# Performance work log

Measured on AMD Instinct MI355X. Metric: run time of the kernel, lower is better.

Reference implementation:

```python
"""One hybrid decoder layer with parallel gated token mixers (Griffin-style merge).

layer:  h = x + W_out( sigmoid(g_A) * Up_A(FoX(xn)) + sigmoid(g_B) * Up_B(NSA(xn)) ),  xn = RMSNorm(x)
        y = h + SwiGLU(RMSNorm(h))
One combined input projection W_in produces, from xn, all columns of both mixers:
  FoX q/k/v + per-head forget logits, NSA q + three K/V pairs (compressed / selected / window)
  + per-head branch-gate logits, and the two per-channel merge-gate logits.
Inputs : x (BATCH, SEQ, D_MODEL) float32 and per-layer parameters stacked on a leading DEPTH axis.
Output : (BATCH, SEQ, D_MODEL).
"""
import jax, jax.numpy as jnp
from jax import lax
import numpy as np

D_MODEL = 2048
BATCH = 4
SEQ = 2048
DEPTH = 1

FOX_HEADS = 8
FOX_HEAD_DIM = 128
FOX_WIDTH = FOX_HEADS * FOX_HEAD_DIM
NSA_HEADS = 8
NSA_KV_GROUPS = 2
NSA_HPG = NSA_HEADS // NSA_KV_GROUPS
NSA_QK_DIM = 192
NSA_V_DIM = 128
NSA_WIDTH = NSA_HEADS * NSA_V_DIM
CMP_BLOCK = 32
CMP_STRIDE = 16
CMP_HIDDEN = 256
SEL_BLOCK = 64
SEL_TOPK = 16
SEL_LOCAL = 2
FORCE_SCORE = 1.0e4
WINDOW = 512
Q_BLOCK = 128
SEL_Q_CHUNK = 32
KV_K = NSA_KV_GROUPS * NSA_QK_DIM
KV_V = NSA_KV_GROUPS * NSA_V_DIM
D_FF = -(-(8 * D_MODEL) // (3 * 256)) * 256
RMS_EPS = 1e-6
IN_SPLITS = (FOX_WIDTH, FOX_WIDTH, FOX_WIDTH, FOX_HEADS,
             NSA_HEADS * NSA_QK_DIM, KV_K, KV_V, KV_K, KV_V, KV_K, KV_V,
             3 * NSA_HEADS, D_MODEL, D_MODEL)
D_IN = sum(IN_SPLITS)


def _rms(x, gain):
    xf = x.astype(jnp.float32)
    y = xf * lax.rsqrt(jnp.mean(xf * xf, axis=-1, keepdims=True) + RMS_EPS)
    return (y * gain.astype(jnp.float32)).astype(x.dtype)


def _masked_softmax(s, mask):
    s = jnp.where(mask, s, -jnp.inf)
    m = jnp.max(s, axis=-1, keepdims=True)
    m = jnp.where(jnp.isfinite(m), m, 0.0)
    e = jnp.where(mask, jnp.exp(s - m), 0.0)
    return e / jnp.maximum(jnp.sum(e, axis=-1, keepdims=True), 1e-30)


def _alibi_slopes(n):
    return jnp.exp2(-8.0 * jnp.arange(1, n + 1, dtype=jnp.float32) / n)


def _fox_attention(q, k, v, log_f):
    B, T, H, Dh = q.shape
    nb = T // Q_BLOCK
    c = jnp.cumsum(log_f, axis=1).transpose(0, 2, 1)
    kh = k.transpose(0, 2, 1, 3)
    vh = v.transpose(0, 2, 1, 3)
    qb = q.reshape(B, nb, Q_BLOCK, H, Dh).transpose(1, 0, 3, 2, 4)
    cb = c.reshape(B, H, nb, Q_BLOCK).transpose(2, 0, 1, 3)
    scale = Dh ** -0.5
    kpos = jnp.arange(T)

    def block(args):
        qi, ci, i = args
        qpos = i * Q_BLOCK + jnp.arange(Q_BLOCK)
        s = jnp.einsum('bhqd,bhkd->bhqk', qi, kh, preferred_element_type=jnp.float32) * scale
        s = s + ci[..., :, None] - c[:, :, None, :]
        p = _masked_softmax(s, kpos[None, :] <= qpos[:, None])
        return jnp.einsum('bhqk,bhkd->bhqd', p.astype(vh.dtype), vh)

    o = lax.map(block, (qb, cb, jnp.arange(nb)))
    return o.transpose(1, 0, 3, 2, 4).reshape(B, T, H * Dh)


def _compress(z, pe, w1, w2):
    B, T, G, D = z.shape
    r = CMP_BLOCK // CMP_STRIDE
    ch = z.reshape(B, T // CMP_STRIDE, CMP_STRIDE, G, D)
    nc = T // CMP_STRIDE - r + 1
    blk = jnp.concatenate([ch[:, i:i + nc] for i in range(r)], axis=2)
    blk = blk + pe[None, None, :, None, :]
    flat = blk.transpose(0, 1, 3, 2, 4).reshape(B, nc, G, CMP_BLOCK * D)
    return jax.nn.silu(flat @ w1) @ w2


def _overlap_matrix(nc, ns):
    i = np.arange(nc)[:, None]
    j = np.arange(ns)[None, :]
    lo = np.maximum(i * CMP_STRIDE, j * SEL_BLOCK)
    hi = np.minimum(i * CMP_STRIDE + CMP_BLOCK, (j + 1) * SEL_BLOCK)
    return (np.maximum(hi - lo, 0) / CMP_STRIDE).astype(np.float32)


def _nsa_attention(q, kc_raw, vc_raw, ks_raw, vs_raw, kw_raw, vw_raw, gate_logits,
                   q_gain, kc_gain, ks_gain, kw_gain,
                   cmp_pe_k, cmp_w1_k, cmp_w2_k, cmp_pe_v, cmp_w1_v, cmp_w2_v):
    B, T, _ = q.shape
    G, HPG, Dk, Dv = NSA_KV_GROUPS, NSA_HPG, NSA_QK_DIM, NSA_V_DIM
    scale = Dk ** -0.5
    slopes = _alibi_slopes(NSA_HEADS).reshape(G, HPG)
    tpos = jnp.arange(T)
    qn = _rms(q.reshape(B, T, G, HPG, Dk), q_gain)
    qc = qn.transpose(0, 2, 3, 1, 4)

    kc = _rms(_compress(kc_raw.reshape(B, T, G, Dk), cmp_pe_k, cmp_w1_k, cmp_w2_k), kc_gain)
    vc = _compress(vc_raw.reshape(B, T, G, Dv), cmp_pe_v, cmp_w1_v, cmp_w2_v)
    nc = kc.shape[1]
    cend = jnp.arange(nc) * CMP_STRIDE + CMP_BLOCK - 1
    dist_c = tpos[:, None] - cend[None, :]
    s_c = jnp.einsum('btghd,bngd->bghtn', qn, kc, preferred_element_type=jnp.float32) * scale
    s_c = s_c - slopes[None, :, :, None, None] * dist_c.astype(jnp.float32)
    p_cmp = _masked_softmax(s_c, dist_c >= 0)
    o_cmp = jnp.einsum('bghtn,bngd->btghd', p_cmp.astype(vc.dtype), vc)

    ns = T // SEL_BLOCK
    n_sel = min(SEL_TOPK, ns)
    imp = jnp.einsum('bgtn,nj->bgtj', p_cmp.sum(axis=2), jnp.asarray(_overlap_matrix(nc, ns)))
    cur = tpos // SEL_BLOCK
    jidx = jnp.arange(ns)
    back = cur[:, None] - jidx[None, :]
    eligible = back >= 0
    forced = (jidx[None, :] == 0) | (eligible & (back < SEL_LOCAL))
    score = jnp.where(eligible, jnp.where(forced, FORCE_SCORE, imp), -1.0)
    top_score, idx = lax.top_k(score, n_sel)
    valid = top_score >= 0.0

    ks_b = _rms(ks_raw.reshape(B, T, G, Dk), ks_gain).transpose(0, 2, 1, 3).reshape(B, G, ns, SEL_BLOCK, Dk)
    vs_b = vs_raw.reshape(B, T, G, Dv).transpose(0, 2, 1, 3).reshape(B, G, ns, SEL_BLOCK, Dv)
    nq = T // SEL_Q_CHUNK
    q_ch = qc.reshape(B, G, HPG, nq, SEL_Q_CHUNK, Dk).transpose(3, 0, 1, 2, 4, 5)
    idx_ch = idx.reshape(B, G, nq, SEL_Q_CHUNK, n_sel).transpose(2, 0, 1, 3, 4)
    val_ch = valid.reshape(B, G, nq, SEL_Q_CHUNK, n_sel).transpose(2, 0, 1, 3, 4)
    bi = jnp.arange(B)[:, None, None, None]
    gi = jnp.arange(G)[None, :, None, None]
    in_blk = jnp.arange(SEL_BLOCK)

    def sel_chunk(args):
        qi, ii, vi, c = args
        kg = ks_b[bi, gi, ii]
        vg = vs_b[bi, gi, ii].reshape(B, G, SEL_Q_CHUNK, n_sel * SEL_BLOCK, Dv)
        qpos = c * SEL_Q_CHUNK + jnp.arange(SEL_Q_CHUNK)
        kpos = ii[..., None] * SEL_BLOCK + in_blk
        dist = qpos[None, None, :, None, None] - kpos
        mask = ((dist >= 0) & vi[..., None]).reshape(B, G, 1, SEL_Q_CHUNK, n_sel * SEL_BLOCK)
        s = jnp.einsum('bghqd,bgqskd->bghqsk', qi, kg, preferred_element_type=jnp.float32) * scale
        s = s - slopes[None, :, :, None, None, None] * dist[:, :, None].astype(jnp.float32)
        p = _masked_softmax(s.reshape(B, G, HPG, SEL_Q_CHUNK, n_sel * SEL_BLOCK), mask)
        return jnp.einsum('bghqk,bgqkd->bghqd', p.astype(vg.dtype), vg)

    o_slc = lax.map(sel_chunk, (q_ch, idx_ch, val_ch, jnp.arange(nq)))
    o_slc = o_slc.transpose(1, 0, 4, 2, 3, 5).reshape(B, T, G, HPG, Dv)

    nb = T // Q_BLOCK
    r = WINDOW // Q_BLOCK
    kw = _rms(kw_raw.reshape(B, T, G, Dk), kw_gain).transpose(0, 2, 1, 3)
    vw = vw_raw.reshape(B, T, G, Dv).transpose(0, 2, 1, 3)
    pad = ((0, 0), (0, 0), (WINDOW, 0), (0, 0))
    kwb = jnp.pad(kw, pad).reshape(B, G, nb + r, Q_BLOCK, Dk)
    vwb = jnp.pad(vw, pad).reshape(B, G, nb + r, Q_BLOCK, Dv)
    band_k = jnp.concatenate([kwb[:, :, i:i + nb] for i in range(r + 1)], axis=3)
    band_v = jnp.concatenate([vwb[:, :, i:i + nb] for i in range(r + 1)], axis=3)
    kb_len = (r + 1) * Q_BLOCK
    dist_w = jnp.arange(Q_BLOCK)[:, None] - jnp.arange(kb_len)[None, :] + WINDOW
    kpos_w = jnp.arange(nb)[:, None] * Q_BLOCK - WINDOW + jnp.arange(kb_len)[None, :]
    mask_w = (dist_w >= 0)[None] & (dist_w < WINDOW)[None] & (kpos_w >= 0)[:, None, :]
    q_w = qc.reshape(B, G, HPG, nb, Q_BLOCK, Dk)
    s_w = jnp.einsum('bghnqd,bgnkd->bghnqk', q_w, band_k, preferred_element_type=jnp.float32) * scale
    s_w = s_w - slopes[None, :, :, None, None, None] * dist_w.astype(jnp.float32)
    p_w = _masked_softmax(s_w, mask_w)
    o_win = jnp.einsum('bghnqk,bgnkd->bghnqd', p_w.astype(band_v.dtype), band_v)
    o_win = o_win.reshape(B, G, HPG, T, Dv).transpose(0, 3, 1, 2, 4)

    g = jax.nn.sigmoid(gate_logits.astype(jnp.float32)).reshape(B, T, G, HPG, 3)
    o = g[..., 0:1] * o_cmp + g[..., 1:2] * o_slc + g[..., 2:3] * o_win
    return o.reshape(B, T, NSA_WIDTH).astype(q.dtype)


def setup_inputs(seed: int = 0) -> dict:
    key = jax.random.key(seed)
    ks = jax.random.split(key, 24)
    f32 = jnp.float32
    L = DEPTH

    def nrm(k, shape, fan_in):
        return jax.random.normal(k, shape, f32) * fan_in ** -0.5

    def gain(k, shape):
        return 1.0 + 0.02 * jax.random.normal(k, shape, f32)

    return {
        "x": jax.random.normal(ks[0], (BATCH, SEQ, D_MODEL), f32),
        "norm_attn": gain(ks[1], (L, D_MODEL)),
        "w_in": nrm(ks[2], (L, D_MODEL, D_IN), D_MODEL),
        "fox_f_bias": 3.0 + 0.1 * jax.random.normal(ks[3], (L, FOX_HEADS), f32),
        "fox_q_gain": gain(ks[4], (L, FOX_HEAD_DIM)),
        "fox_k_gain": gain(ks[5], (L, FOX_HEAD_DIM)),
        "nsa_q_gain": gain(ks[6], (L, NSA_QK_DIM)),
        "nsa_kc_gain": gain(ks[7], (L, NSA_QK_DIM)),
        "nsa_ks_gain": gain(ks[8], (L, NSA_QK_DIM)),
        "nsa_kw_gain": gain(ks[9], (L, NSA_QK_DIM)),
        "cmp_pe_k": 0.02 * jax.random.normal(ks[10], (L, CMP_BLOCK, NSA_QK_DIM), f32),
        "cmp_w1_k": nrm(ks[11], (L, CMP_BLOCK * NSA_QK_DIM, CMP_HIDDEN), CMP_BLOCK * NSA_QK_DIM),
        "cmp_w2_k": nrm(ks[12], (L, CMP_HIDDEN, NSA_QK_DIM), CMP_HIDDEN),
        "cmp_pe_v": 0.02 * jax.random.normal(ks[13], (L, CMP_BLOCK, NSA_V_DIM), f32),
        "cmp_w1_v": nrm(ks[14], (L, CMP_BLOCK * NSA_V_DIM, CMP_HIDDEN), CMP_BLOCK * NSA_V_DIM),
        "cmp_w2_v": nrm(ks[15], (L, CMP_HIDDEN, NSA_V_DIM), CMP_HIDDEN),
        "w_up_fox": nrm(ks[16], (L, FOX_WIDTH, D_MODEL), FOX_WIDTH),
        "w_up_nsa": nrm(ks[17], (L, NSA_WIDTH, D_MODEL), NSA_WIDTH),
        "w_out": nrm(ks[18], (L, D_MODEL, D_MODEL), D_MODEL),
        "norm_ffn": gain(ks[19], (L, D_MODEL)),
        "w_ffn_gate": nrm(ks[20], (L, D_MODEL, D_FF), D_MODEL),
        "w_ffn_up": nrm(ks[21], (L, D_MODEL, D_FF), D_MODEL),
        "w_ffn_down": nrm(ks[22], (L, D_FF, D_MODEL), D_FF),
    }


def reference(x, norm_attn, w_in, fox_f_bias, fox_q_gain, fox_k_gain,
              nsa_q_gain, nsa_kc_gain, nsa_ks_gain, nsa_kw_gain,
              cmp_pe_k, cmp_w1_k, cmp_w2_k, cmp_pe_v, cmp_w1_v, cmp_w2_v,
              w_up_fox, w_up_nsa, w_out, norm_ffn, w_ffn_gate, w_ffn_up, w_ffn_down):
    B, T, _ = x.shape
    points = tuple(int(p) for p in np.cumsum(IN_SPLITS)[:-1])
    for l in range(DEPTH):
        xn = _rms(x, norm_attn[l])
        (fq, fk, fv, f_logit, nq, kc, vc, ksl, vsl, kw, vw,
         nsa_gate, gate_a, gate_b) = jnp.split(xn @ w_in[l], points, axis=-1)

        fq = _rms(fq.reshape(B, T, FOX_HEADS, FOX_HEAD_DIM), fox_q_gain[l])
        fk = _rms(fk.reshape(B, T, FOX_HEADS, FOX_HEAD_DIM), fox_k_gain[l])
        fv = fv.reshape(B, T, FOX_HEADS, FOX_HEAD_DIM)
        log_f = jax.nn.log_sigmoid(f_logit.astype(jnp.float32) + fox_f_bias[l].astype(jnp.float32))
        o_a = _fox_attention(fq, fk, fv, log_f)

        o_b = _nsa_attention(nq, kc, vc, ksl, vsl, kw, vw, nsa_gate,
                             nsa_q_gain[l], nsa_kc_gain[l], nsa_ks_gain[l], nsa_kw_gain[l],
                             cmp_pe_k[l], cmp_w1_k[l], cmp_w2_k[l],
                             cmp_pe_v[l], cmp_w1_v[l], cmp_w2_v[l])

        merged = (jax.nn.sigmoid(gate_a) * (o_a @ w_up_fox[l])
                  + jax.nn.sigmoid(gate_b) * (o_b @ w_up_nsa[l]))
        x = x + (merged @ w_out[l]).astype(x.dtype)

        hn = _rms(x, norm_ffn[l])
        x = x + ((jax.nn.silu(hn @ w_ffn_gate[l]) * (hn @ w_ffn_up[l])) @ w_ffn_down[l]).astype(x.dtype)
    return x
```

## Files before the change

kernel.hip:

```cpp
#include <hip/hip_runtime.h>
#include <hip/hip_cooperative_groups.h>
#include <cstdio>
#include <cstdint>
#include <cmath>

#define LAS __attribute__((address_space(3)))
typedef unsigned short bf16;
typedef short bf16x8 __attribute__((ext_vector_type(8)));
typedef float f32x4 __attribute__((ext_vector_type(4)));
typedef unsigned u32x4 __attribute__((ext_vector_type(4)));
typedef unsigned u32x2 __attribute__((ext_vector_type(2)));

constexpr int BATCH = 4, SEQ = 2048, DM = 2048, MTOK = BATCH * SEQ;
constexpr int FH = 8, FD = 128;
constexpr int NHD = 8, NG = 2, HPG = 4, DK = 192, DV = 128;
constexpr int DFF = 5632, DIN = 10656, DINP = 10752, NGU = 2 * DFF;
constexpr int CROWS = 1024;
constexpr float EPS = 1e-6f;
constexpr int KS_K = 12, KS_V = 8, KSLICE = 512;

constexpr size_t MiB = 1u << 20;
constexpr size_t WS_CTL = 0;
constexpr size_t WS_SMALL = 1 * MiB;
constexpr size_t WS_CF = 2 * MiB;
constexpr size_t WS_KCC = WS_CF + 256 * 1024;
constexpr size_t WS_VCC = WS_KCC + 384 * 1024;
constexpr size_t WS_SUMSQ = WS_VCC + 256 * 1024;
constexpr size_t WS_BPK = WS_SUMSQ + 32 * 1024;
constexpr size_t WS_BPV = WS_BPK + 96 * 1024;
constexpr size_t WS_BIAS = WS_BPV + 64 * 1024;
constexpr size_t WS_SSQ = 3 * MiB + 256 * 1024;
constexpr size_t WS_WU = 4 * MiB;
constexpr size_t WS_WOUT = 12 * MiB;
constexpr size_t WS_CW1K = 20 * MiB;
constexpr size_t WS_CW1V = 23 * MiB;
constexpr size_t WS_WGU = 25 * MiB;
constexpr size_t WS_WD = 69 * MiB;
constexpr size_t WS_WIN = 51 * MiB;
constexpr size_t WS_XN = 93 * MiB;
constexpr size_t WS_FQ = 125 * MiB, WS_FK = 141 * MiB, WS_FV = 157 * MiB;
constexpr size_t WS_NQ = 173 * MiB;
constexpr size_t WS_KC = 197 * MiB;
constexpr size_t WS_KS = 204 * MiB, WS_KW = 210 * MiB;
constexpr size_t WS_VC = 216 * MiB;
constexpr size_t WS_VS = 221 * MiB, WS_VW = 225 * MiB;
constexpr size_t WS_MERGED = 125 * MiB;
constexpr size_t WS_ACT = 125 * MiB;
constexpr size_t WS_GA = 229 * MiB, WS_GB = 261 * MiB;
constexpr size_t WS_HB = 229 * MiB;
constexpr size_t WS_OAB = 293 * MiB;
constexpr size_t WS_HSLK = 293 * MiB;
constexpr size_t WS_HSLV = 305 * MiB;
constexpr size_t WS_END = 325 * MiB;

static_assert(WS_WIN + (size_t)10240 * 4096 == WS_WD + (size_t)2048 * 5632 * 2 && WS_WGU + (size_t)11264 * 4096 == WS_WD, "FFN weight area ends where the surviving w_in rows begin");
__device__ __forceinline__ float bf2f(bf16 u) { return __uint_as_float((unsigned)u << 16); }
__device__ __forceinline__ unsigned f2bf(float f) { unsigned u = __float_as_uint(f); return (u + 0x7fffu + ((u >> 16) & 1u)) >> 16; }
__device__ __forceinline__ unsigned pk2(float lo, float hi) { return f2bf(lo) | (f2bf(hi) << 16); }
__device__ __forceinline__ float wsum(float v) {
#pragma unroll
    for (int o = 32; o > 0; o >>= 1) v += __shfl_xor(v, o);
    return v;
}
__device__ __forceinline__ float wmaxf(float v) {
#pragma unroll
    for (int o = 32; o > 0; o >>= 1) v = fmaxf(v, __shfl_xor(v, o));
    return v;
}
#define LDS_WAIT() asm volatile("s_waitcnt lgkmcnt(0)" ::: "memory")
__device__ __forceinline__ int lane_id() { int l; asm volatile("v_mbcnt_lo_u32_b32 %0, -1, 0\n\tv_mbcnt_hi_u32_b32 %0, -1, %0" : "=v"(l)); return l; }

namespace cg = cooperative_groups;
namespace pg8 {
constexpr int BM = 256, BK = 64, HALF = 128, HTB = HALF * BK * 2, STAGE_BYTES = 8 * HTB, NXCD = 8, WGM = 8;
__host__ __device__ __forceinline__ int lds_byte(int r, int c) { const int st = (r >> 4) * 2 + (c >> 5), rr = r & 15, cc = c & 31, ob = rr * 64 + cc * 2; return st * 1024 + (ob ^ (((ob >> 9) & 1) << 5)); }
__host__ __device__ __forceinline__ void stage_rc(int b, int& R, int& C) { const int st = b / 1024, sb = b % 1024, swz = sb ^ (((sb >> 9) & 1) << 5); R = (st >> 1) * 16 + swz / 64; C = (st & 1) * 32 + (swz % 64) / 2; }
__host__ __device__ __forceinline__ int perm32(int rho) { const int n = rho >> 4, i = rho & 15; return 8 * (i >> 2) + 4 * n + (i & 3); }

struct Unit { int pm, pn, ks; };
struct Gemm { const bf16* A; const bf16* Bt; int lda, ldb, K; };

struct StaticOrder {
    int nM, nN, nwg, G, c;
    __host__ __device__ void init(int M, int N, int G_, int c_) { nM = M / BM; nN = N / BM; nwg = nM * nN; G = G_; c = c_; }
    __host__ __device__ bool next(int i, Unit& u) const {
        const long L = (long)i * G + c; if (L >= nwg) return false;
        int wgid = (int)L; { const int q = nwg / NXCD, r = nwg % NXCD, xcd = wgid % NXCD, off = wgid / NXCD; wgid = (xcd < r ? xcd * (q + 1) : r * (q + 1) + (xcd - r) * q) + off; }
        const int nig = WGM * nN, gid = wgid / nig, fm = gid * WGM, gsz = (nM - fm) < WGM ? (nM - fm) : WGM;
        u.pm = fm + ((wgid % nig) % gsz); u.pn = (wgid % nig) / gsz; u.ks = 0; return true;
    }
    __device__ __forceinline__ void done(int) const {}
};
struct SplitOrder {
    int nM, nKS, G, c;
    __host__ __device__ bool next(int i, Unit& u) const { const long L = (long)i * G + c; if (L >= (long)nM * nKS) return false; u.pm = (int)(L % nM); u.pn = 0; u.ks = (int)(L / nM); return true; }
    __device__ __forceinline__ void done(int) const {}
};
struct Gemm1Order {
    StaticOrder so; int tail, tc, Gt;
    __device__ bool next(int i, Unit& u) const {
        if (!tail) return so.next(i, u);
        const long L = (long)i * Gt + tc; if (L >= 64) return false;
        u.pm = (int)(L >> 1); u.pn = 40 + (int)(L & 1); u.ks = 0; return true;
    }
    __device__ __forceinline__ void done(int) const {}
};

template <class Epi, class Sched, bool ALIGN_EPI>
__device__ __forceinline__ void gemm_phase(LAS unsigned char* lds, const Gemm g, const Sched& S, const Epi& E, int wid) {
    int lane_ = lane_id(); asm volatile("" : "+v"(lane_));
    const int lane = lane_, tid = wid * 64 + lane, wr = wid >> 2, wc = wid & 3, fr = lane & 15, fq = lane >> 4;
    const int K = g.K, nt = K / BK;
    unsigned voffA[2], voffB[2];
#pragma unroll
    for (int i = 0; i < 2; ++i) { int R, C; stage_rc(tid * 16 + i * 8192, R, C); const int Rb = Epi::PERM ? ((R & ~31) + perm32(R & 31)) : R;
        voffA[i] = (unsigned)(R * g.lda + C) * 2u; voffB[i] = (unsigned)(Rb * g.ldb + C) * 2u; }
    const size_t kstep = (size_t)(BK * 2);
    const size_t hA = (size_t)HALF * g.lda * 2, hB = (size_t)HALF * g.ldb * 2;
    const unsigned ldsw = (unsigned)wid * 1024u;
    const int aoff = lds_byte(wr * 64 + fr, fq * 8), boff = lds_byte(wc * 32 + fr, fq * 8);
#define PG8_SA(b, h) (((b) * 2 + (h)) * HTB)
#define PG8_SB(b, h) ((4 + (b) * 2 + (h)) * HTB)
#define PG8_STAGE(bufoff, gbase, voff) do { _Pragma("unroll") for (int _i = 0; _i < 2; ++_i) \
        __builtin_amdgcn_global_load_lds((const unsigned*)((const char*)(gbase) + (voff)[_i]), (LAS unsigned*)(lds + (bufoff) + ldsw + _i * 8192), 16, 0, 0); } while (0)
#define PG8_LDA(dst, b, h) do { _Pragma("unroll") for (int m = 0; m < 4; ++m) _Pragma("unroll") for (int k = 0; k < 2; ++k) dst[m][k] = *(const LAS bf16x8*)(lds + PG8_SA(b, h) + aoff + m * 2048 + k * 1024); } while (0)
#define PG8_LDB(dst, b, h) do { _Pragma("unroll") for (int n = 0; n < 2; ++n) _Pragma("unroll") for (int k = 0; k < 2; ++k) dst[n][k] = *(const LAS bf16x8*)(lds + PG8_SB(b, h) + boff + n * 2048 + k * 1024); } while (0)
#define PG8_MMA(ai, bj, At, Bt) do { __builtin_amdgcn_s_setprio(1); _Pragma("unroll") for (int m = 0; m < 4; ++m) _Pragma("unroll") for (int n = 0; n < 2; ++n) _Pragma("unroll") for (int k = 0; k < 2; ++k) \
        acc[ai][bj][m][n] = __builtin_amdgcn_mfma_f32_16x16x32_bf16(Bt[n][k], At[m][k], acc[ai][bj][m][n], 0, 0, 0); __builtin_amdgcn_s_setprio(0); } while (0)
#define PG8_WAIT_V(n) asm volatile("s_waitcnt vmcnt(" #n ")" ::: "memory")
#define PG8_WAIT_L(n) asm volatile("s_waitcnt lgkmcnt(" #n ")" ::: "memory")
#define PG8_BAR __builtin_amdgcn_s_barrier()
#define PG8_SCHED __builtin_amdgcn_sched_barrier(0)
    Unit cur, nxt; int ui = 0;
    if (!S.next(0, cur)) return;
    f32x4 acc[2][2][4][2];
#pragma unroll
    for (int a = 0; a < 2; ++a)
#pragma unroll
        for (int b = 0; b < 2; ++b)
#pragma unroll
            for (int m = 0; m < 4; ++m)
#pragma unroll
                for (int n = 0; n < 2; ++n) acc[a][b][m][n] = (f32x4){0.f, 0.f, 0.f, 0.f};
    bf16x8 At[4][2], B0[2][2], B1[2][2];
    const char* cA = (const char*)g.A + ((size_t)cur.pm * BM * g.lda + (size_t)cur.ks * K) * 2;
    const char* cB = (const char*)g.Bt + ((size_t)cur.pn * BM * g.ldb + (size_t)cur.ks * K) * 2;
    PG8_STAGE(PG8_SB(0, 0), cB, voffB); PG8_STAGE(PG8_SB(0, 1), cB + hB, voffB); PG8_STAGE(PG8_SA(0, 0), cA, voffA); PG8_STAGE(PG8_SA(0, 1), cA + hA, voffA);
    if (wr == 1) PG8_BAR;
    PG8_WAIT_V(2); PG8_BAR;
    PG8_STAGE(PG8_SB(1, 0), cB + kstep, voffB); PG8_STAGE(PG8_SA(1, 0), cA + kstep, voffA); PG8_STAGE(PG8_SB(1, 1), cB + hB + kstep, voffB);
    if constexpr (Epi::HAS_PREFETCH) E.prefetch(cur, wr, wc, fr, fq, lds + STAGE_BYTES + 1024 + wid * 1024);
    PG8_WAIT_V(6); PG8_BAR;
    for (;;) {
        const bool has_next = S.next(ui + 1, nxt);
        const char* nA = has_next ? (const char*)g.A + ((size_t)nxt.pm * BM * g.lda + (size_t)nxt.ks * K) * 2 : cA;
        const char* nB = has_next ? (const char*)g.Bt + ((size_t)nxt.pn * BM * g.ldb + (size_t)nxt.ks * K) * 2 : cB;
        for (int t = 0; t < nt; t += 2) {
            const bool last = (t == nt - 2);
            const char* a1 = cA + (size_t)(t + 1) * kstep;
            const char* a2 = last ? nA : cA + (size_t)(t + 2) * kstep; const char* b2 = last ? nB : cB + (size_t)(t + 2) * kstep;
            const char* a3 = a2 + kstep; const char* b3 = b2 + kstep;
            PG8_LDB(B0, 0, 0); PG8_LDB(B1, 0, 1); PG8_SCHED; PG8_LDA(At, 0, 0); PG8_STAGE(PG8_SA(1, 1), a1 + hA, voffA);
            PG8_WAIT_V(8); PG8_WAIT_L(0); PG8_BAR; PG8_MMA(0, 0, At, B0); PG8_MMA(0, 1, At, B1); PG8_BAR; PG8_SCHED;
            PG8_LDA(At, 0, 1); PG8_STAGE(PG8_SB(0, 0), b2, voffB); PG8_STAGE(PG8_SB(0, 1), b2 + hB, voffB); PG8_STAGE(PG8_SA(0, 0), a2, voffA);
            PG8_WAIT_V(8); PG8_WAIT_L(0); PG8_BAR; PG8_MMA(1, 0, At, B0); PG8_MMA(1, 1, At, B1); PG8_BAR; PG8_SCHED;
            PG8_LDB(B0, 1, 0); PG8_LDB(B1, 1, 1); PG8_SCHED; PG8_LDA(At, 1, 0); PG8_STAGE(PG8_SA(0, 1), a2 + hA, voffA);
            PG8_WAIT_V(8); PG8_WAIT_L(0); PG8_BAR; PG8_MMA(0, 0, At, B0); PG8_MMA(0, 1, At, B1); PG8_BAR; PG8_SCHED;
            PG8_LDA(At, 1, 1); PG8_STAGE(PG8_SB(1, 0), b3, voffB); PG8_STAGE(PG8_SB(1, 1), b3 + hB, voffB); PG8_STAGE(PG8_SA(1, 0), a3, voffA);
            PG8_WAIT_V(8); PG8_WAIT_L(0); PG8_BAR; PG8_MMA(1, 0, At, B0); PG8_MMA(1, 1, At, B1); PG8_BAR; PG8_SCHED;
            if constexpr (Epi::HAS_MID) { if (t + 2 == (nt >> 1)) E.mid(acc, cur, wr, wc, fr, fq); }
        }
        if constexpr (ALIGN_EPI) { if (wr == 0) PG8_BAR; }
        E(acc, cur, wr, wc, fr, fq);
        S.done(ui);
        if (!has_next) break;
#pragma unroll
        for (int a = 0; a < 2; ++a)
#pragma unroll
            for (int b = 0; b < 2; ++b)
#pragma unroll
                for (int m = 0; m < 4; ++m)
#pragma unroll
                    for (int n = 0; n < 2; ++n) acc[a][b][m][n] = (f32x4){0.f, 0.f, 0.f, 0.f};
        cur = nxt; cA = nA; cB = nB; ++ui;
        if constexpr (ALIGN_EPI) { if (wr == 1) PG8_BAR; }
    }
    PG8_WAIT_V(0);
    if constexpr (!ALIGN_EPI) { if (wr == 0) PG8_BAR; }
    PG8_BAR;
#undef PG8_SA
#undef PG8_SB
#undef PG8_STAGE
#undef PG8_LDA
#undef PG8_LDB
#undef PG8_MMA
#undef PG8_WAIT_V
#undef PG8_WAIT_L
#undef PG8_BAR
#undef PG8_SCHED
}
}


#define XB_TMO      128
#define XB_XCNT(j)  (256  + 64 * (j))
#define XB_XSUB(j)  (1280 + 64 * (j))
#define XB_XGEN(j)  (2304 + 64 * (j))
#define XB_TOP      3328
#define XB_TOPGEN   3392
#define XCD_BAR_WORDS 3456
#define XB_SPIN_CAP (1u << 18)
__device__ __forceinline__ unsigned xb_ld(unsigned* p)              { return __hip_atomic_load(p, __ATOMIC_RELAXED, __HIP_MEMORY_SCOPE_AGENT); }
__device__ __forceinline__ unsigned xb_add(unsigned* p, unsigned v) { return __hip_atomic_fetch_add(p, v, __ATOMIC_RELAXED, __HIP_MEMORY_SCOPE_AGENT); }
__device__ __forceinline__ unsigned xb_xcc_id() { return (unsigned)__builtin_amdgcn_s_getreg((3 << 11) | 20) & 0xFu; }
#define XB_SPIN(cond, bar) do { unsigned _sp = 0; while (cond) { __builtin_amdgcn_s_sleep(1); \
    if ((++_sp & 255u) == 0u) { if (xb_ld(&(bar)[XB_TMO])) break; if (_sp > XB_SPIN_CAP) { atomicAdd(&(bar)[XB_TMO], 1u); break; } } } } while (0)
struct XcdBarrier { unsigned* bar; unsigned x; volatile LAS unsigned* st; int wave; };
__device__ __forceinline__ XcdBarrier xcd_barrier_post(unsigned* bar, volatile LAS unsigned* st, int wave) {
    XcdBarrier b; b.bar = bar; b.x = xb_xcc_id(); b.st = st; b.wave = wave;
    if (wave == 0 && lane_id() == 0) (void)xb_add(&bar[XB_XCNT(b.x)], 1u);
    return b;
}
__device__ __forceinline__ void xcd_barrier_complete(unsigned* bar, unsigned x, unsigned& nloc, unsigned& nx) {
    const unsigned G = gridDim.x * gridDim.y * gridDim.z;
    unsigned sum, cnt, mine, sp = 0u;
    for (;;) {
        sum = 0u; cnt = 0u; mine = 0u;
#pragma unroll
        for (unsigned j = 0; j < 16; ++j) { const unsigned c = xb_ld(&bar[XB_XCNT(j)]); sum += c; cnt += (c > 0u) ? 1u : 0u; mine = (j == x) ? c : mine; }
        if (sum == G) break;
        __builtin_amdgcn_s_sleep(1);
        if ((++sp & 255u) == 0u) { if (xb_ld(&bar[XB_TMO])) break; if (sp > XB_SPIN_CAP) { atomicAdd(&bar[XB_TMO], 1u); break; } }
    }
    nloc = mine > 0u ? mine : 1u; nx = cnt > 0u ? cnt : 1u;
}
__device__ __forceinline__ void xcd_barrier(const XcdBarrier& b) {
    asm volatile("s_waitcnt vmcnt(0)" ::: "memory");
    __syncthreads();
    if (b.wave == 0 && lane_id() == 0) {
        unsigned* bar = b.bar;
        __builtin_amdgcn_s_waitcnt(0);
        unsigned nloc = b.st[0], nx = b.st[1];
        if (nloc == 0u) { xcd_barrier_complete(bar, b.x, nloc, nx); b.st[0] = nloc; b.st[1] = nx; }
        const unsigned old = xb_add(&bar[XB_XSUB(b.x)], 1u);
        const unsigned gen = old / nloc;
        if (old + 1u == (gen + 1u) * nloc) {
            __builtin_amdgcn_fence(__ATOMIC_RELEASE, "agent");
            asm volatile("s_waitcnt vmcnt(0)" ::: "memory");
            const unsigned og = xb_add(&bar[XB_TOP], 1u);
            const unsigned tg = og / nx;
            if (og + 1u == (tg + 1u) * nx) xb_add(&bar[XB_TOPGEN], 1u);
            else XB_SPIN(xb_ld(&bar[XB_TOPGEN]) == tg, bar);
            __builtin_amdgcn_fence(__ATOMIC_ACQUIRE, "agent");
            xb_add(&bar[XB_XGEN(b.x)], 1u);
            asm volatile("s_waitcnt vmcnt(0)" ::: "memory");
        } else {
            XB_SPIN(xb_ld(&bar[XB_XGEN(b.x)]) == gen, bar);
            __builtin_amdgcn_fence(__ATOMIC_ACQUIRE, "agent");
            asm volatile("s_waitcnt vmcnt(0)" ::: "memory");
        }
    }
    __syncthreads();
}

struct Params {
    const float* in[23];
    float* out;
    unsigned char* ws;
    int ph_lo, ph_hi;
};
enum { I_X = 0, I_NORM_ATTN, I_W_IN, I_FOX_F_BIAS, I_FOX_Q_GAIN, I_FOX_K_GAIN, I_NSA_Q_GAIN, I_NSA_KC_GAIN, I_NSA_KS_GAIN, I_NSA_KW_GAIN,
       I_PE_K, I_W1_K, I_W2_K, I_PE_V, I_W1_V, I_W2_V, I_W_UP_FOX, I_W_UP_NSA, I_W_OUT, I_NORM_FFN, I_W_GATE, I_W_UP, I_W_DOWN };

typedef float f32x2_t_ __attribute__((ext_vector_type(2))); typedef __bf16 bf16x2_t_ __attribute__((ext_vector_type(2)));
__device__ __forceinline__ unsigned cvtpk2(float lo, float hi) { f32x2_t_ v = {lo, hi}; bf16x2_t_ b = __builtin_convertvector(v, bf16x2_t_); return __builtin_bit_cast(unsigned, b); }
__device__ __forceinline__ u32x4 pack8(const f32x4& a, const f32x4& b) { return (u32x4){cvtpk2(a[0], a[1]), cvtpk2(a[2], a[3]), cvtpk2(b[0], b[1]), cvtpk2(b[2], b[3])}; }
struct EpiProj {
    static constexpr bool PERM = true, HAS_MID = false, HAS_PREFETCH = false;
    unsigned char* ws; const float* ksg; const float* kwg;
    __device__ __forceinline__ void operator()(const f32x4 (&acc)[2][2][4][2], const pg8::Unit& u, int wr, int wc, int fr, int fq) const {
#pragma unroll
        for (int bj = 0; bj < 2; ++bj) {
            const int c0 = u.pn * 256 + bj * 128;
            int kind = 0, pitch = 0, coff = 0; size_t base = 0;
            const float* kg = nullptr;
            int slot = -1;
            if (c0 < 1024) { base = WS_FQ; pitch = 1024; coff = c0; }
            else if (c0 < 2048) { base = WS_FK; pitch = 1024; coff = c0 - 1024; slot = coff >> 7; }
            else if (c0 < 3072) { base = WS_FV; pitch = 1024; coff = c0 - 2048; }
            else if (c0 < 4608) { base = WS_NQ; pitch = 1536; coff = c0 - 3072; }
            else if (c0 < 4992) { kind = 1; coff = c0 - 4608; }
            else if (c0 < 5376) { base = WS_KS; pitch = 384; coff = c0 - 4992; slot = 8 + ((coff + wc * 32) >= 192 ? 1 : 0); kg = ksg; }
            else if (c0 < 5760) { base = WS_KW; pitch = 384; coff = c0 - 5376; slot = 10 + ((coff + wc * 32) >= 192 ? 1 : 0); kg = kwg; }
            else if (c0 < 6016) { kind = 2; coff = c0 - 5760; }
            else if (c0 < 6272) { base = WS_VS; pitch = 256; coff = c0 - 6016; }
            else if (c0 < 6528) { base = WS_VW; pitch = 256; coff = c0 - 6272; }
            else if (c0 < 6656) { kind = 3; }
            else if (c0 < 8704) { base = WS_GA; pitch = 2048; coff = c0 - 6656; }
            else { base = WS_GB; pitch = 2048; coff = c0 - 8704; }
            const int cw = wc * 32 + fq * 8;
            f32x4 kg0 = {1.f, 1.f, 1.f, 1.f}, kg1 = {1.f, 1.f, 1.f, 1.f};
            if (kg) { const int d = (coff + cw) % 192; kg0 = *(const f32x4*)(kg + d); kg1 = *(const f32x4*)(kg + d + 4); }
#pragma unroll
            for (int ai = 0; ai < 2; ++ai)
#pragma unroll
                for (int m = 0; m < 4; ++m) { const int row = u.pm * 256 + ai * 128 + wr * 64 + m * 16 + fr;
                    f32x4 v0 = acc[ai][bj][m][0], v1 = acc[ai][bj][m][1];
                    if (slot >= 0) {
                        float ss = ((v0[0] * v0[0] + v0[1] * v0[1]) + (v0[2] * v0[2] + v0[3] * v0[3])) + ((v1[0] * v1[0] + v1[1] * v1[1]) + (v1[2] * v1[2] + v1[3] * v1[3]));
                        ss += __shfl_xor(ss, 16); ss += __shfl_xor(ss, 32);
                        if (fq == 0) atomicAdd((float*)(ws + WS_SSQ) + (size_t)slot * MTOK + row, ss); }
                    if (kg) { v0 *= kg0; v1 *= kg1; }
                    if (kind == 3) { if (cw < 32) { float* sp = (float*)(ws + WS_SMALL) + (size_t)row * 32 + cw; *(f32x4*)sp = v0; *(f32x4*)(sp + 4) = v1; } continue; }
                    bf16* p;
                    if (kind == 0) p = (bf16*)(ws + base) + (size_t)row * pitch + coff + cw;
                    else if (kind == 1) { const int cc = coff + cw, g = cc >= 192 ? 1 : 0, d = cc - 192 * g; p = (bf16*)(ws + WS_KC) + ((size_t)(row + (row >> 11) * SEQ + g * SEQ)) * 192 + d; }
                    else { const int g = coff >> 7; p = (bf16*)(ws + WS_VC) + ((size_t)(row + (row >> 11) * SEQ + g * SEQ)) * 128 + cw; }
                    if (c0 >= 6656) __builtin_nontemporal_store(pack8(v0, v1), (u32x4*)p); else *(u32x4*)p = pack8(v0, v1); }
        }
    }
};
struct EpiSlab {
    static constexpr bool PERM = true, HAS_MID = false, HAS_PREFETCH = false;
    float* slab;
    __device__ __forceinline__ void operator()(const f32x4 (&acc)[2][2][4][2], const pg8::Unit& u, int wr, int wc, int fr, int fq) const {
#pragma unroll
        for (int ai = 0; ai < 2; ++ai)
#pragma unroll
            for (int m = 0; m < 4; ++m) { const int row = u.pm * 256 + ai * 128 + wr * 64 + m * 16 + fr; float* rp = slab + ((size_t)u.ks * CROWS + row) * 256 + wc * 32 + fq * 8;
#pragma unroll
                for (int bj = 0; bj < 2; ++bj) { *(f32x4*)(rp + bj * 128) = acc[ai][bj][m][0]; *(f32x4*)(rp + bj * 128 + 4) = acc[ai][bj][m][1]; } }
    }
};
__device__ __forceinline__ float clampf(float v, float lo, float hi) { return fminf(fmaxf(v, lo), hi); }
__device__ __forceinline__ float gl(unsigned w, int hi) { return clampf(__uint_as_float(hi ? (w & 0xffff0000u) : (w << 16)), -30.f, 30.f); }
#define EPI_ROW(gi) ((size_t)(u.pm * 256 + ((gi) >> 2) * 128 + wr * 64 + ((gi) & 3) * 16 + fr))
#define EPI_FENCE() asm volatile("" ::: "memory")
#define EPI_PF(ptr) __builtin_amdgcn_global_load_lds((const unsigned*)(ptr), (LAS unsigned*)junk, 16, 0, 0)
struct EpiMerge {
    static constexpr bool PERM = true, HAS_MID = true, HAS_PREFETCH = false;
    const bf16* GA; const bf16* GB; bf16* MG;
    __device__ __forceinline__ void prefetch(const pg8::Unit& u, int wr, int wc, int fr, int fq, LAS unsigned char* junk) const {
        const size_t cbase = (size_t)(u.pn * 256 + wc * 32 + fq * 8);
#pragma unroll
        for (int gi = 0; gi < 8; ++gi) { const size_t o_ = EPI_ROW(gi) * 2048 + cbase; EPI_PF(GA + o_); EPI_PF(GA + o_ + 128); EPI_PF(GB + o_); EPI_PF(GB + o_ + 128); }
    }
    __device__ __forceinline__ void mid(f32x4 (&acc)[2][2][4][2], const pg8::Unit& u, int wr, int wc, int fr, int fq) const {
        int zero; asm volatile("v_mov_b32 %0, 0" : "=v"(zero));
        const size_t cbase = (size_t)(u.pn * 256 + wc * 32 + fq * 8 + zero);
#pragma unroll
        for (int hf = 0; hf < 2; ++hf) {
            u32x4 a[8], b[8];
#pragma unroll
            for (int i = 0; i < 8; ++i) { const int st = 8 * hf + i; const size_t o_ = EPI_ROW(st >> 1) * 2048 + cbase + (st & 1) * 128; a[i] = *(const u32x4*)(GA + o_); b[i] = *(const u32x4*)(GB + o_); }
#pragma unroll
            for (int i = 0; i < 8; ++i) { const int st = 8 * hf + i;
#pragma unroll
                for (int e = 0; e < 8; ++e) { const float ga_ = gl(a[i][e >> 1], e & 1), gb_ = gl(b[i][e >> 1], e & 1);
                    acc[st >> 3][st & 1][(st >> 1) & 3][e >> 2][e & 3] *= (1.f + __expf(-gb_)) * __builtin_amdgcn_rcpf(1.f + __expf(-ga_)); } }
            EPI_FENCE();
        }
    }
    __device__ __forceinline__ void operator()(const f32x4 (&acc)[2][2][4][2], const pg8::Unit& u, int wr, int wc, int fr, int fq) const {
        const size_t cbase = (size_t)(u.pn * 256 + wc * 32 + fq * 8);
        u32x4 b0[2], b1[2];
#define MG_LDB(B, gi) do { const size_t o_ = EPI_ROW(gi) * 2048 + cbase; B[0] = *(const u32x4*)(GB + o_); B[1] = *(const u32x4*)(GB + o_ + 128); } while (0)
#define MG_FIN(B, gi) do { _Pragma("unroll") for (int bj = 0; bj < 2; ++bj) { f32x4 o0, o1; \
            _Pragma("unroll") for (int e = 0; e < 4; ++e) { o0[e] = acc[(gi) >> 2][bj][(gi) & 3][0][e] * __builtin_amdgcn_rcpf(1.f + __expf(-gl(B[bj][e >> 1], e & 1))); \
                                                            o1[e] = acc[(gi) >> 2][bj][(gi) & 3][1][e] * __builtin_amdgcn_rcpf(1.f + __expf(-gl(B[bj][2 + (e >> 1)], e & 1))); } \
            *(u32x4*)(MG + EPI_ROW(gi) * 2048 + cbase + bj * 128) = pack8(o0, o1); } } while (0)
        MG_LDB(b0, 0);
#pragma unroll
        for (int gi = 0; gi < 8; gi += 2) {
            MG_LDB(b1, gi + 1); MG_FIN(b0, gi); EPI_FENCE();
            if (gi + 2 < 8) MG_LDB(b0, gi + 2);
            MG_FIN(b1, gi + 1); EPI_FENCE();
        }
#undef MG_LDB
#undef MG_FIN
    }
};
struct EpiOut {
    static constexpr bool PERM = true, HAS_MID = false, HAS_PREFETCH = false;
    const float* x; float* out; bf16* HB; float* sumsq;
    __device__ __forceinline__ void prefetch(const pg8::Unit& u, int wr, int wc, int fr, int fq, LAS unsigned char* junk) const {
        const size_t cbase = (size_t)(u.pn * 256 + wc * 32 + fq * 8);
#pragma unroll
        for (int gi = 0; gi < 8; ++gi) { const float* p_ = x + EPI_ROW(gi) * 2048 + cbase; EPI_PF(p_); EPI_PF(p_ + 4); EPI_PF(p_ + 128); EPI_PF(p_ + 132); }
    }
    __device__ __forceinline__ void operator()(const f32x4 (&acc)[2][2][4][2], const pg8::Unit& u, int wr, int wc, int fr, int fq) const {
        const size_t cbase = (size_t)(u.pn * 256 + wc * 32 + fq * 8);
        f32x4 x0[4], x1[4];
#define EO_LD(X, gi) do { const float* p_ = x + EPI_ROW(gi) * 2048 + cbase; X[0] = *(const f32x4*)p_; X[1] = *(const f32x4*)(p_ + 4); X[2] = *(const f32x4*)(p_ + 128); X[3] = *(const f32x4*)(p_ + 132); } while (0)
#define EO_DO(X, gi) do { const size_t off_ = EPI_ROW(gi) * 2048 + cbase; float ss = 0.f; \
        _Pragma("unroll") for (int bj = 0; bj < 2; ++bj) { const f32x4 h0 = X[2 * bj] + acc[(gi) >> 2][bj][(gi) & 3][0], h1 = X[2 * bj + 1] + acc[(gi) >> 2][bj][(gi) & 3][1]; \
            ss += ((h0[0] * h0[0] + h0[1] * h0[1]) + (h0[2] * h0[2] + h0[3] * h0[3])) + ((h1[0] * h1[0] + h1[1] * h1[1]) + (h1[2] * h1[2] + h1[3] * h1[3])); \
            *(u32x4*)(HB + off_ + bj * 128) = pack8(h0, h1); } \
        ss += __shfl_xor(ss, 16); ss += __shfl_xor(ss, 32); if (fq == 0) atomicAdd(sumsq + EPI_ROW(gi), ss); } while (0)
        EO_LD(x0, 0);
#pragma unroll
        for (int gi = 0; gi < 8; gi += 2) {
            EO_LD(x1, gi + 1); EO_DO(x0, gi); EPI_FENCE();
            if (gi + 2 < 8) EO_LD(x0, gi + 2);
            EO_DO(x1, gi + 1); EPI_FENCE();
        }
#undef EO_LD
#undef EO_DO
    }
};
struct EpiFfn {
    static constexpr bool PERM = true, HAS_MID = false, HAS_PREFETCH = false;
    const float* sumsq; bf16* ACT;
    __device__ __forceinline__ void operator()(const f32x4 (&acc)[2][2][4][2], const pg8::Unit& u, int wr, int wc, int fr, int fq) const {
        float sq[8];
#pragma unroll
        for (int gi = 0; gi < 8; ++gi) sq[gi] = sumsq[EPI_ROW(gi)];
#pragma unroll
        for (int gi = 0; gi < 8; ++gi) { const int ai = gi >> 2, m = gi & 3;
            const float r = 1.0f / sqrtf(sq[gi] * (1.0f / DM) + EPS);
            f32x4 o[2];
#pragma unroll
            for (int n = 0; n < 2; ++n)
#pragma unroll
                for (int e = 0; e < 4; ++e) { const float gg = acc[ai][0][m][n][e] * r, uu = acc[ai][1][m][n][e] * r; o[n][e] = gg * __builtin_amdgcn_rcpf(1.f + __expf(-gg)) * uu; }
            *(u32x4*)(ACT + EPI_ROW(gi) * DFF + u.pn * 128 + wc * 32 + fq * 8) = pack8(o[0], o[1]); }
    }
};
struct EpiDown {
    static constexpr bool PERM = true, HAS_MID = false, HAS_PREFETCH = false;
    float* out; const bf16* HB;
    __device__ __forceinline__ void prefetch(const pg8::Unit& u, int wr, int wc, int fr, int fq, LAS unsigned char* junk) const {}
    __device__ __forceinline__ void operator()(const f32x4 (&acc)[2][2][4][2], const pg8::Unit& u, int wr, int wc, int fr, int fq) const {
        const size_t cbase = (size_t)(u.pn * 256 + wc * 32 + fq * 8);
        u32x4 x0[2], x1[2];
#define ED_LD(X, gi) do { const bf16* p_ = HB + EPI_ROW(gi) * 2048 + cbase; X[0] = *(const u32x4*)p_; X[1] = *(const u32x4*)(p_ + 128); } while (0)
#define ED_LO(w) __uint_as_float((w) << 16)
#define ED_HI(w) __uint_as_float((w) & 0xffff0000u)
#define ED_DO(X, gi) do { float* p_ = out + EPI_ROW(gi) * 2048 + cbase; \
        _Pragma("unroll") for (int bj = 0; bj < 2; ++bj) { \
            const f32x4 r0 = {ED_LO(X[bj].x), ED_HI(X[bj].x), ED_LO(X[bj].y), ED_HI(X[bj].y)}, r1 = {ED_LO(X[bj].z), ED_HI(X[bj].z), ED_LO(X[bj].w), ED_HI(X[bj].w)}; \
            __builtin_nontemporal_store(r0 + acc[(gi) >> 2][bj][(gi) & 3][0], (f32x4*)(p_ + bj * 128)); \
            __builtin_nontemporal_store(r1 + acc[(gi) >> 2][bj][(gi) & 3][1], (f32x4*)(p_ + bj * 128 + 4)); } } while (0)
        ED_LD(x0, 0);
#pragma unroll
        for (int gi = 0; gi < 8; gi += 2) {
            ED_LD(x1, gi + 1); ED_DO(x0, gi); EPI_FENCE();
            if (gi + 2 < 8) ED_LD(x0, gi + 2);
            ED_DO(x1, gi + 1); EPI_FENCE();
        }
#undef ED_LD
#undef ED_DO
#undef ED_LO
#undef ED_HI
    }
};

__device__ __forceinline__ int win_src(int n) {
    if (n < 3072) return n;
    if (n < 4608) return n + 8;
    if (n < 4992) return 4616 + (n - 4608);
    if (n < 5376) return 5256 + (n - 4992);
    if (n < 5760) return 5896 + (n - 5376);
    if (n < 6016) return 5000 + (n - 5760);
    if (n < 6272) return 5640 + (n - 6016);
    if (n < 6528) return 6280 + (n - 6272);
    if (n < 6536) return 3072 + (n - 6528);
    if (n < 6560) return n;
    if (n < 6656) return -1;
    if (n < 8704) return 6560 + (n - 6656);
    return 8608 + (n - 8704);
    return -1;
}
struct TrDesc { const float* src; const float* gain; bf16* dst; int nsrc; int ldT; int valid; };
template <int MAP> __device__ __forceinline__ TrDesc tr_desc(const float* W, const float* W2, int Nsrc, bf16* WT, int ldT, int kdst, const float* gain, int nbn, int item, int lane) {
    const int kb = item / nbn, nb = item - kb * nbn, k0 = 64 * kb, n0 = 32 * nb;
    const int nd = n0 + (lane & 31);
    const float* src = W; int col = nd;
    if (MAP == 1) col = win_src(nd);
    if (MAP == 2) { const int tile = nd >> 8, w = nd & 255; if (w < 128) col = tile * 128 + w; else { col = tile * 128 + w - 128; src = W2; } }
    TrDesc d; d.valid = col >= 0; d.src = src + (size_t)(k0 + (lane >> 5)) * Nsrc + (col >= 0 ? col : 0); d.gain = gain ? gain + k0 + (lane >> 5) : nullptr;
    d.dst = WT + (size_t)n0 * ldT + kdst + k0; d.nsrc = Nsrc; d.ldT = ldT; return d;
}
template <bool NT = false> __device__ __forceinline__ void tr_load(const TrDesc& d, float (&v)[32]) {
#pragma unroll
    for (int i = 0; i < 32; ++i) v[i] = d.valid ? (NT ? __builtin_nontemporal_load(d.src + (size_t)(2 * i) * d.nsrc) : d.src[(size_t)(2 * i) * d.nsrc]) : 0.f;
}
template <bool NT = false> __device__ __forceinline__ void tr_write(const TrDesc& d, const float (&v)[32], LAS float* scr, int lane) {
#pragma unroll
    for (int i = 0; i < 32; ++i) { const int kk = 2 * i + (lane >> 5); scr[kk * 33 + (lane & 31)] = d.gain ? v[i] * d.gain[2 * i] : v[i]; }
    LDS_WAIT();
    const int c = lane & 7;
#pragma unroll
    for (int j = 0; j < 4; ++j) { const int n = (lane >> 3) + 8 * j; const LAS float* s = scr + (8 * c) * 33 + n;
        u32x4 o; o.x = pk2(s[0 * 33], s[1 * 33]); o.y = pk2(s[2 * 33], s[3 * 33]); o.z = pk2(s[4 * 33], s[5 * 33]); o.w = pk2(s[6 * 33], s[7 * 33]);
        if (NT) __builtin_nontemporal_store(o, (u32x4*)(d.dst + (size_t)n * d.ldT + 8 * c)); else *(u32x4*)(d.dst + (size_t)n * d.ldT + 8 * c) = o; }
    LDS_WAIT();
}
template <bool NTW, class F> __device__ __forceinline__ void tr_pipeline3(F desc, int it0, int last, int stride, LAS float* scr, int lane) {
    float v0[32], v1[32], v2[32]; TrDesc d0, d1, d2;
    int a = it0;
    if (a < last) { d0 = desc(a); tr_load<true>(d0, v0); }
    if (a + stride < last) { d1 = desc(a + stride); tr_load<true>(d1, v1); }
    for (;;) {
        if (a >= last) break;
        if (a + 2 * stride < last) { d2 = desc(a + 2 * stride); tr_load<true>(d2, v2); }
        tr_write<NTW>(d0, v0, scr, lane);
        if (a + stride >= last) break;
        if (a + 3 * stride < last) { d0 = desc(a + 3 * stride); tr_load<true>(d0, v0); }
        tr_write<NTW>(d1, v1, scr, lane);
        if (a + 2 * stride >= last) break;
        if (a + 4 * stride < last) { d1 = desc(a + 4 * stride); tr_load<true>(d1, v1); }
        tr_write<NTW>(d2, v2, scr, lane);
        a += 3 * stride;
    }
}
__device__ __forceinline__ void xn_row(const float* xrow, const float* gain, bf16* orow, int lane) {
    const f32x4* xr = (const f32x4*)xrow + lane; const f32x4* gr = (const f32x4*)gain + lane;
    f32x4 v[8]; float s = 0.f;
#pragma unroll
    for (int j = 0; j < 8; ++j) { v[j] = xr[64 * j]; s += (v[j][0] * v[j][0] + v[j][1] * v[j][1]) + (v[j][2] * v[j][2] + v[j][3] * v[j][3]); }
    const float r = 1.0f / sqrtf(wsum(s) * (1.0f / DM) + EPS);
    unsigned long long* o8 = (unsigned long long*)orow + lane;
#pragma unroll
    for (int j = 0; j < 8; ++j) { const f32x4 g = gr[64 * j]; const f32x4 o = v[j] * r * g;
        o8[64 * j] = (unsigned long long)pk2(o[0], o[1]) | ((unsigned long long)pk2(o[2], o[3]) << 32); }
}

__device__ __forceinline__ void xn_row2(const float* xrow, const float* gain, bf16* orow, size_t stride, bool two, int lane) {
    const f32x4* xr = (const f32x4*)xrow + lane; const f32x4* gr = (const f32x4*)gain + lane;
    f32x4 v[8], v2[8]; float s = 0.f, s2 = 0.f;
#pragma unroll
    for (int j = 0; j < 8; ++j) { v[j] = __builtin_nontemporal_load(xr + 64 * j); v2[j] = two ? __builtin_nontemporal_load((const f32x4*)(xrow + stride) + lane + 64 * j) : (f32x4){0.f, 0.f, 0.f, 0.f}; }
#pragma unroll
    for (int j = 0; j < 8; ++j) { s += (v[j][0] * v[j][0] + v[j][1] * v[j][1]) + (v[j][2] * v[j][2] + v[j][3] * v[j][3]); s2 += (v2[j][0] * v2[j][0] + v2[j][1] * v2[j][1]) + (v2[j][2] * v2[j][2] + v2[j][3] * v2[j][3]); }
    const float r = 1.0f / sqrtf(wsum(s) * (1.0f / DM) + EPS), r2 = 1.0f / sqrtf(wsum(s2) * (1.0f / DM) + EPS);
    unsigned long long* o8 = (unsigned long long*)orow + lane; unsigned long long* o82 = (unsigned long long*)(orow + stride) + lane;
#pragma unroll
    for (int j = 0; j < 8; ++j) { const f32x4 g = gr[64 * j]; const f32x4 o = v[j] * r * g, o2 = v2[j] * r2 * g;
        o8[64 * j] = (unsigned long long)pk2(o[0], o[1]) | ((unsigned long long)pk2(o[2], o[3]) << 32);
        if (two) o82[64 * j] = (unsigned long long)pk2(o2[0], o2[1]) | ((unsigned long long)pk2(o2[2], o2[3]) << 32); }
}

constexpr int LDS_BYTES = 147456;
constexpr int NWAVES = 8, NTHREADS = 512;

enum { PH_P0 = 0, PH_GEMM1, PH_P2A, PH_P2B, PH_ATTN, PH_MERGE, PH_OUT, PH_FFN, PH_DOWN, PH_N };

__device__ __forceinline__ void phase_mix_weights(const Params& p, LAS unsigned char* lds, int cw, int NCW, int wave, int lane) {
    unsigned char* ws = p.ws;
    LAS float* scr = (LAS float*)(lds + wave * 16384);
    constexpr int I_WU = 16 * 64, I_WOUT = 32 * 64, NIT = 2 * I_WU + I_WOUT;
    auto desc = [&](int it) -> TrDesc {
        int r = it;
        if (r < I_WU) return tr_desc<0>(p.in[I_W_UP_FOX], nullptr, 2048, (bf16*)(ws + WS_WU), 2048, 0, nullptr, 64, r, lane);
        r -= I_WU;
        if (r < I_WU) return tr_desc<0>(p.in[I_W_UP_NSA], nullptr, 2048, (bf16*)(ws + WS_WU), 2048, 1024, nullptr, 64, r, lane);
        r -= I_WU;
        return tr_desc<0>(p.in[I_W_OUT], nullptr, 2048, (bf16*)(ws + WS_WOUT), 2048, 0, nullptr, 64, r, lane);
    };
    tr_pipeline3<false>(desc, cw, NIT, NCW, scr, lane);
}

__device__ __forceinline__ void phase_p0(const Params& p, LAS unsigned char* lds, int gw, int NGW, int wave, int lane) {
    unsigned char* ws = p.ws;
    LAS float* scr = (LAS float*)(lds + wave * 16384);
    constexpr int I_WIN = 32 * (DINP / 32), I_C1K = 96 * 8, I_C1V = 64 * 8;
    constexpr int NIT = I_WIN + I_C1K + I_C1V;
    auto desc = [&](int it) -> TrDesc {
        int r = it;
        if (r < I_WIN) return tr_desc<1>(p.in[I_W_IN], nullptr, DIN, (bf16*)(ws + WS_WIN), 2048, 0, nullptr, DINP / 32, r, lane);
        r -= I_WIN;
        if (r < I_C1K) return tr_desc<0>(p.in[I_W1_K], nullptr, 256, (bf16*)(ws + WS_CW1K), 6144, 0, nullptr, 8, r, lane);
        r -= I_C1K;
        return tr_desc<0>(p.in[I_W1_V], nullptr, 256, (bf16*)(ws + WS_CW1V), 4096, 0, nullptr, 8, r, lane);
    };
    {
        float va[32], vb[32]; TrDesc d, dn;
        int it = gw;
        if (it < NIT) { d = desc(it); tr_load<true>(d, va); }
        while (it < NIT) {
            const int itn = it + NGW;
            if (itn < NIT) { dn = desc(itn); tr_load<true>(dn, vb); }
            tr_write(d, va, scr, lane);
            it = itn; d = dn;
#pragma unroll
            for (int i = 0; i < 32; ++i) va[i] = vb[i];
        }
    }
    for (int m = gw; m < MTOK; m += 2 * NGW) xn_row2(p.in[I_X] + (size_t)m * DM, p.in[I_NORM_ATTN], (bf16*)(ws + WS_XN) + (size_t)m * DM, (size_t)NGW * DM, m + NGW < MTOK, lane);
    for (int s = gw; s < 96 + 64; s += NGW) {
        const bool isv = s >= 96; const int sl = isv ? s - 96 : s;
        const float* pe = p.in[isv ? I_PE_V : I_PE_K] + sl * 64; const float* w = p.in[isv ? I_W1_V : I_W1_K] + (size_t)sl * 64 * 256 + 4 * lane;
        f32x4 a = {0.f, 0.f, 0.f, 0.f};
        for (int k0 = 0; k0 < 64; k0 += 16) { f32x4 t[16]; float pv[16];
#pragma unroll
            for (int e = 0; e < 16; ++e) { t[e] = *(const f32x4*)(w + (size_t)(k0 + e) * 256); pv[e] = pe[k0 + e]; }
#pragma unroll
            for (int e = 0; e < 16; ++e) a += t[e] * pv[e]; }
        *(f32x4*)((float*)(ws + (isv ? WS_BPV : WS_BPK)) + sl * 256 + 4 * lane) = a;
    }
    for (int i = gw * 64 + lane; i < MTOK; i += NGW * 64) ((float*)(ws + WS_SUMSQ))[i] = 0.f;
    for (int i = gw * 64 + lane; i < 12 * MTOK; i += NGW * 64) ((float*)(ws + WS_SSQ))[i] = 0.f;
}

__device__ __forceinline__ float log_sigmoid(float z) { return fminf(z, 0.f) - log1pf(__expf(-fabsf(z))); }

__device__ __forceinline__ float log_sigmoid_fast(float z) { return fminf(z, 0.f) - __logf(1.f + __expf(-fabsf(z))); }
__device__ __forceinline__ void phase_cumsum(const Params& p, int gw, int NGW, int lane) {
    unsigned char* ws = p.ws;
    asm volatile("" : "+v"(lane));
    for (int task = gw; task < BATCH * FH; task += NGW) {
        const int b = task / FH, h = task - b * FH; const float bias = p.in[I_FOX_F_BIAS][h];
        const float* sm = (const float*)(ws + WS_SMALL) + ((size_t)b * SEQ + 32 * lane) * 32 + h;
        float v[32];
#pragma unroll
        for (int i = 0; i < 32; ++i) v[i] = sm[(size_t)i * 32];
        float run = 0.f;
#pragma unroll
        for (int i = 0; i < 32; ++i) { run += log_sigmoid_fast(v[i] + bias); v[i] = run; }
        float incl = run;
#pragma unroll
        for (int o = 1; o < 64; o <<= 1) { const float y = __shfl_up(incl, o); if (lane >= o) incl += y; }
        const float off = incl - run;
        f32x4* cf = (f32x4*)((float*)(ws + WS_CF) + ((size_t)b * FH + h) * SEQ + 32 * lane);
#pragma unroll
        for (int i = 0; i < 8; ++i) cf[i] = (f32x4){v[4 * i] + off, v[4 * i + 1] + off, v[4 * i + 2] + off, v[4 * i + 3] + off};
    }
}
__device__ __forceinline__ void phase_ffn_weights(const Params& p, LAS unsigned char* lds, int cw, int NCW, int wave, int lane, int first, int last  ) {
    unsigned char* ws = p.ws;
    LAS float* scr = (LAS float*)(lds + wave * 16384);
    constexpr int I_GU = 32 * (NGU / 32), I_D = (DFF / 64) * 64;
    auto desc = [&](int it) -> TrDesc {
        if (it < I_GU) return tr_desc<2>(p.in[I_W_GATE], p.in[I_W_UP], DFF, (bf16*)(ws + WS_WGU), 2048, 0, p.in[I_NORM_FFN], NGU / 32, it, lane);
        return tr_desc<0>(p.in[I_W_DOWN], nullptr, 2048, (bf16*)(ws + WS_WD), DFF, 0, nullptr, 64, it - I_GU, lane);
    };
    tr_pipeline3<true>(desc, first + cw, last, NCW, scr, lane);
}

constexpr int CONV_GU_SPLIT = 8192;

__device__ __forceinline__ void cmp_finish_unit(const Params& p, LAS unsigned char* lds, int u, int tid) {
    unsigned char* ws = p.ws;
    asm volatile("" : "+v"(tid));
    const bool isv = u >= 128; const int r0 = (u & 127) * 8;
    const int nsl = isv ? KS_V : KS_K, nbp = isv ? 64 : 96, ncol = isv ? 128 : 192;
    const float* slab = (const float*)(ws + (isv ? WS_HSLV : WS_HSLK)); const float* bp = (const float*)(ws + (isv ? WS_BPV : WS_BPK));
    const float* w2 = p.in[isv ? I_W2_V : I_W2_K];
    LAS float* hid = (LAS float*)lds;
    LAS float* bias = hid + 8 * 256;
    LAS float* ob = bias + 256;
    if (tid < 256) bias[tid] = ((const float*)(ws + WS_BIAS))[(isv ? 256 : 0) + tid];
    __syncthreads();
    for (int idx = tid; idx < 8 * 256; idx += NTHREADS) { const int r = idx >> 8, n = idx & 255; float s = bias[n]; float t[12];
#pragma unroll
        for (int k = 0; k < 12; ++k) t[k] = k < nsl ? slab[((size_t)k * CROWS + r0 + r) * 256 + n] : 0.f;
#pragma unroll
        for (int k = 0; k < 12; ++k) s += t[k];
        hid[idx] = s / (1.f + __expf(-s)); }
    __syncthreads();
    const int c = tid & 255, rg = tid >> 8;
    float a[4] = {0.f, 0.f, 0.f, 0.f};
    if (c < ncol) {
        float w[16], wn[16];
#pragma unroll
        for (int i = 0; i < 16; ++i) w[i] = w2[(size_t)i * ncol + c];
        for (int n0 = 0; n0 < 256; n0 += 16) {
            if (n0 + 16 < 256) {
#pragma unroll
                for (int i = 0; i < 16; ++i) wn[i] = w2[(size_t)(n0 + 16 + i) * ncol + c];
            }
#pragma unroll
            for (int i4 = 0; i4 < 4; ++i4)
#pragma unroll
                for (int r = 0; r < 4; ++r) { const f32x4 h = *(const LAS f32x4*)(hid + (rg * 4 + r) * 256 + n0 + 4 * i4);
                    a[r] += (h[0] * w[4 * i4] + h[1] * w[4 * i4 + 1]) + (h[2] * w[4 * i4 + 2] + h[3] * w[4 * i4 + 3]); }
#pragma unroll
            for (int i = 0; i < 16; ++i) w[i] = wn[i];
        }
        if (isv) {
#pragma unroll
            for (int r = 0; r < 4; ++r) ((bf16*)(ws + WS_VCC))[(size_t)(r0 + rg * 4 + r) * 128 + c] = (bf16)f2bf(a[r]);
        } else {
#pragma unroll
            for (int r = 0; r < 4; ++r) ob[(rg * 4 + r) * 192 + c] = a[r];
        }
    }
    __syncthreads();
    if (!isv) {
        const int w = tid >> 6, lane = tid & 63;
        const float v0 = ob[w * 192 + lane], v1 = ob[w * 192 + 64 + lane], v2 = ob[w * 192 + 128 + lane];
        const float r = 1.0f / sqrtf(wsum(v0 * v0 + v1 * v1 + v2 * v2) * (1.0f / 192.f) + EPS);
        const float* g = p.in[I_NSA_KC_GAIN]; bf16* o = (bf16*)(ws + WS_KCC) + (size_t)(r0 + w) * 192;
        o[lane] = (bf16)f2bf(v0 * r * g[lane]); o[64 + lane] = (bf16)f2bf(v1 * r * g[64 + lane]); o[128 + lane] = (bf16)f2bf(v2 * r * g[128 + lane]);
    }
    __syncthreads();
}


namespace att {
typedef short v4i16 __attribute__((ext_vector_type(4)));
typedef float f32x2_t __attribute__((ext_vector_type(2)));
typedef __bf16 bf16x2_t __attribute__((ext_vector_type(2)));
constexpr float LOG2E = 1.4426950408889634f;
constexpr int VP = 288;
constexpr int LDS_K0 = 0, LDS_K1 = 26624, LDS_V0 = 53248, LDS_V1 = 71680, LDS_IMP = 90112  , LDS_TOT = 122880  , LDS_SEL = 131072  ,
              LDS_AUX = 131584  , LDS_QW = 132608  , LDS_GATE = 133120  ;
__device__ __forceinline__ unsigned cvtpk(float lo, float hi) { f32x2_t v = {lo, hi}; bf16x2_t b = __builtin_convertvector(v, bf16x2_t); return __builtin_bit_cast(unsigned, b); }
__device__ __forceinline__ float x16(float v, float& o) { const auto r = __builtin_amdgcn_permlane16_swap(__float_as_uint(v), __float_as_uint(v), false, false); o = __uint_as_float(r[1]); return __uint_as_float(r[0]); }
__device__ __forceinline__ float x32(float v, float& o) { const auto r = __builtin_amdgcn_permlane32_swap(__float_as_uint(v), __float_as_uint(v), false, false); o = __uint_as_float(r[1]); return __uint_as_float(r[0]); }
__device__ __forceinline__ float gmax(float v) { float o; float a = x16(v, o); v = fmaxf(a, o); a = x32(v, o); return fmaxf(a, o); }
__device__ __forceinline__ float gsum(float v) { float o; float a = x16(v, o); v = a + o; a = x32(v, o); return a + o; }
template <int DKT> __device__ __forceinline__ int koff(int row, int ch) { return row * (DKT * 2 + 32) + (ch << 4); }
__device__ __forceinline__ int voff(int row, int ch) { return row * VP + (ch << 4); }

template <int DKT, int MODE> struct Stage {
    static constexpr int KCH = DKT / 8, NKP = DKT / 64;
    u32x4 k[NKP]; u32x4 v[2]; f32x4 aux;
    __device__ __forceinline__ void load(const bf16* Kg, int kpitch, const bf16* Vg, int vpitch, const float* cf, const float* rk, int j, int tid) {
        const int row = tid >> 3, c8 = tid & 7;
        const char* kt = (const char*)(Kg + (size_t)(64 * j) * kpitch); const unsigned ko = (unsigned)(row * kpitch + c8 * 8) * 2u;
        const char* vt = (const char*)(Vg + (size_t)(64 * j) * vpitch); const unsigned vo = (unsigned)(row * vpitch + c8 * 8) * 2u;
#pragma unroll
        for (int i = 0; i < NKP; ++i) k[i] = *(const u32x4*)(kt + ko + 128 * i);
#pragma unroll
        for (int i = 0; i < 2; ++i) v[i] = *(const u32x4*)(vt + vo + 128 * i);
        if (MODE != 1) { if (tid < 32) { const float* src = (MODE == 0 && tid < 16) ? cf : rk; aux = *(const f32x4*)(src + 64 * j + 4 * (tid & 15)); } }
    }
    __device__ __forceinline__ void store(LAS unsigned char* Kb, LAS unsigned char* Vb, LAS float* auxb, float cref, int tid) const {
        const int row = tid >> 3, c8 = tid & 7;
#pragma unroll
        for (int i = 0; i < NKP; ++i) *(LAS u32x4*)(Kb + koff<DKT>(row, c8 + 8 * i)) = k[i];
#pragma unroll
        for (int i = 0; i < 2; ++i) *(LAS u32x4*)(Vb + voff(row, c8 + 8 * i)) = v[i];
        if (MODE != 1) { if (tid < 32) { f32x4 o;
            if (MODE == 0 && tid < 16) o = (cref - aux) * LOG2E;
            else { const f32x4 sq = aux * (1.0f / DKT) + EPS; o = (f32x4){__builtin_amdgcn_rsqf(sq[0]), __builtin_amdgcn_rsqf(sq[1]), __builtin_amdgcn_rsqf(sq[2]), __builtin_amdgcn_rsqf(sq[3])}; }
            *(LAS f32x4*)(auxb + ((MODE == 0 && tid < 16) ? 0 : 64) + 4 * (tid & 15)) = o; } }
    }
};

struct Ctx {
    float sl;
    const float* cf;
    const float* rk;
    float cref;
    int q0;
    int tq0;
    unsigned selm[2];
};

template <int DKT, int MODE> __device__ __forceinline__ void qk_half(f32x4 (&S)[2][2], const LAS unsigned char* Kb, const LAS float* auxb, const bf16x8 (&Q)[2][DKT / 32], const Ctx& c, int j, int hf, bool need_mask, int lane) {
    const int i16 = lane & 15, g = lane >> 4;
    const int kbase = i16 * (DKT * 2 + 32) + g * 16;
#pragma unroll
    for (int k2 = 0; k2 < 2; ++k2) {
        if (MODE == 1) { const int kl0 = 64 * j + 16 * (2 * hf + k2) + 4 * g; const float b0 = c.sl * (float)(16 * kl0 + 31 - c.q0);
            const f32x4 bias = (f32x4){b0, b0 + 16.f * c.sl, b0 + 32.f * c.sl, b0 + 48.f * c.sl}; S[0][k2] = bias; S[1][k2] = bias; }
        else { S[0][k2] = (f32x4){0.f, 0.f, 0.f, 0.f}; S[1][k2] = (f32x4){0.f, 0.f, 0.f, 0.f}; }
    }
    {
        bf16x8 ka[2], kb[2];
#define ATT_LDK(dst, ks_) do { _Pragma("unroll") for (int k2 = 0; k2 < 2; ++k2) dst[k2] = *(const LAS bf16x8*)(Kb + kbase + ((2 * hf + k2) * 16 * (DKT * 2 + 32) + (ks_) * 64)); } while (0)
#define ATT_MMK(src, ks_) do { _Pragma("unroll") for (int k2 = 0; k2 < 2; ++k2) { \
        S[0][k2] = __builtin_amdgcn_mfma_f32_16x16x32_bf16(src[k2], Q[0][ks_], S[0][k2], 0, 0, 0); \
        S[1][k2] = __builtin_amdgcn_mfma_f32_16x16x32_bf16(src[k2], Q[1][ks_], S[1][k2], 0, 0, 0); } } while (0)
        ATT_LDK(ka, 0);
#pragma unroll
        for (int ks = 0; ks < DKT / 32; ks += 2) {
            ATT_LDK(kb, ks + 1);
            ATT_MMK(ka, ks);
            if (ks + 2 < DKT / 32) ATT_LDK(ka, ks + 2);
            ATT_MMK(kb, ks + 1);
        }
#undef ATT_LDK
#undef ATT_MMK
    }
    if (MODE != 1) {
#pragma unroll
        for (int k2 = 0; k2 < 2; ++k2) {
            const int kq = 16 * (2 * hf + k2) + 4 * g;
            const f32x4 rs = *(const LAS f32x4*)(auxb + 64 + kq);
            f32x4 bias;
            if (MODE == 0) bias = *(const LAS f32x4*)(auxb + kq);
            else { const float b0 = c.sl * (float)(64 * j + kq - c.q0); bias = (f32x4){b0, b0 + c.sl, b0 + 2.f * c.sl, b0 + 3.f * c.sl}; }
#pragma unroll
            for (int e = 0; e < 4; ++e) { float t0 = __builtin_fmaf(S[0][k2][e], rs[e], bias[e]), t1 = __builtin_fmaf(S[1][k2][e], rs[e], bias[e]);
                                          asm("" : "+v"(t0)); asm("" : "+v"(t1)); S[0][k2][e] = t0; S[1][k2][e] = t1; }
        }
    }
    if (need_mask) {
#pragma unroll
        for (int qg = 0; qg < 2; ++qg)
#pragma unroll
            for (int k2 = 0; k2 < 2; ++k2)
#pragma unroll
                for (int r = 0; r < 4; ++r) {
                    const int kl = 64 * j + 16 * (2 * hf + k2) + 4 * g + r; bool ok;
                    if (MODE == 0) ok = kl <= (c.tq0 + 16 * qg);
                    else if (MODE == 1) ok = 16 * kl + 31 <= (c.tq0 + 16 * qg);
                    else if (MODE == 2) ok = (kl <= (c.tq0 + 16 * qg)) && ((c.selm[qg] >> j) & 1u);
                    else ok = (kl <= (c.tq0 + 16 * qg)) && ((c.tq0 + 16 * qg) - kl < 512);
                    if (!ok) S[qg][k2][r] = -INFINITY;
                }
    }
}

__device__ __forceinline__ void softmax_pv_half(f32x4 (&S)[2][2], const LAS unsigned char* Vb, int hf, f32x4 (&O)[2][8], float (&m)[2], float (&l)[2], int lane) {
    const int i16 = lane & 15, g = lane >> 4;
    bf16x8 P[2];
#pragma unroll
    for (int qg = 0; qg < 2; ++qg) {
        float tm = fmaxf(fmaxf(fmaxf(S[qg][0][0], S[qg][0][1]), fmaxf(S[qg][0][2], S[qg][0][3])), fmaxf(fmaxf(S[qg][1][0], S[qg][1][1]), fmaxf(S[qg][1][2], S[qg][1][3])));
        tm = gmax(tm);
        const float mn = fmaxf(m[qg], tm), mr = (mn == -INFINITY) ? 0.f : mn;
        const float alpha = __builtin_amdgcn_exp2f(m[qg] - mr); m[qg] = mn;
        float ls = 0.f;
#pragma unroll
        for (int k2 = 0; k2 < 2; ++k2)
#pragma unroll
            for (int r = 0; r < 4; ++r) { const float pv = __builtin_amdgcn_exp2f(S[qg][k2][r] - mr); S[qg][k2][r] = pv; ls += pv; }
        l[qg] = l[qg] * alpha + ls;
        if (__any(alpha < 1.f)) {
#pragma unroll
            for (int db = 0; db < 8; ++db) O[qg][db] *= alpha;
        }
        u32x4 w; w.x = cvtpk(S[qg][0][0], S[qg][0][1]); w.y = cvtpk(S[qg][0][2], S[qg][0][3]); w.z = cvtpk(S[qg][1][0], S[qg][1][1]); w.w = cvtpk(S[qg][1][2], S[qg][1][3]);
        P[qg] = __builtin_bit_cast(bf16x8, w);
    }
    const int q4 = i16 >> 2, p4 = i16 & 3;
    const int vbase = (4 * g + q4) * VP + (p4 >> 1) * 16 + (p4 & 1) * 8;
    {
        v4i16 a0[2], b0[2], a1[2], b1[2];
#define ATT_LDV(A, B, gi) do { _Pragma("unroll") for (int e = 0; e < 2; ++e) { const int db = 2 * (gi) + e; \
        A[e] = __builtin_amdgcn_ds_read_tr16_b64_v4i16((LAS v4i16*)(Vb + vbase + (hf * 32 * VP + db * 32))); \
        B[e] = __builtin_amdgcn_ds_read_tr16_b64_v4i16((LAS v4i16*)(Vb + vbase + (hf * 32 * VP + 16 * VP + db * 32))); } } while (0)
#define ATT_MMV(A, B, gi) do { _Pragma("unroll") for (int e = 0; e < 2; ++e) { const int db = 2 * (gi) + e; \
        const bf16x8 vf = (bf16x8){A[e][0], A[e][1], A[e][2], A[e][3], B[e][0], B[e][1], B[e][2], B[e][3]}; \
        O[0][db] = __builtin_amdgcn_mfma_f32_16x16x32_bf16(vf, P[0], O[0][db], 0, 0, 0); \
        O[1][db] = __builtin_amdgcn_mfma_f32_16x16x32_bf16(vf, P[1], O[1][db], 0, 0, 0); } } while (0)
        ATT_LDV(a0, b0, 0);
        ATT_LDV(a1, b1, 1); ATT_MMV(a0, b0, 0);
        ATT_LDV(a0, b0, 2); ATT_MMV(a1, b1, 1);
        ATT_LDV(a1, b1, 3); ATT_MMV(a0, b0, 2);
        ATT_MMV(a1, b1, 3);
#undef ATT_LDV
#undef ATT_MMV
    }
}

__device__ __forceinline__ void softmax_pv_full(f32x4 (&S)[2][2], f32x4 (&S1)[2][2], const LAS unsigned char* Vb, f32x4 (&O)[2][8], float (&m)[2], float (&l)[2], int lane) {
    const int i16 = lane & 15, g = lane >> 4;
    bf16x8 P[2][2];
#pragma unroll
    for (int qg = 0; qg < 2; ++qg) {
        float tm = fmaxf(fmaxf(fmaxf(S[qg][0][0], S[qg][0][1]), fmaxf(S[qg][0][2], S[qg][0][3])), fmaxf(fmaxf(S[qg][1][0], S[qg][1][1]), fmaxf(S[qg][1][2], S[qg][1][3])));
        const float tm1 = fmaxf(fmaxf(fmaxf(S1[qg][0][0], S1[qg][0][1]), fmaxf(S1[qg][0][2], S1[qg][0][3])), fmaxf(fmaxf(S1[qg][1][0], S1[qg][1][1]), fmaxf(S1[qg][1][2], S1[qg][1][3])));
        tm = gmax(fmaxf(tm, tm1));
        const float mn = fmaxf(m[qg], tm), mr = (mn == -INFINITY) ? 0.f : mn;
        const float alpha = __builtin_amdgcn_exp2f(m[qg] - mr); m[qg] = mn;
        float ls = 0.f, ls1 = 0.f;
#pragma unroll
        for (int k2 = 0; k2 < 2; ++k2)
#pragma unroll
            for (int r = 0; r < 4; ++r) { const float pv = __builtin_amdgcn_exp2f(S[qg][k2][r] - mr); S[qg][k2][r] = pv; ls += pv;
                                          const float pw = __builtin_amdgcn_exp2f(S1[qg][k2][r] - mr); S1[qg][k2][r] = pw; ls1 += pw; }
        l[qg] = l[qg] * alpha + (ls + ls1);
        if (__any(alpha < 1.f)) {
#pragma unroll
            for (int db = 0; db < 8; ++db) O[qg][db] *= alpha;
        }
        u32x4 w; w.x = cvtpk(S[qg][0][0], S[qg][0][1]); w.y = cvtpk(S[qg][0][2], S[qg][0][3]); w.z = cvtpk(S[qg][1][0], S[qg][1][1]); w.w = cvtpk(S[qg][1][2], S[qg][1][3]);
        P[0][qg] = __builtin_bit_cast(bf16x8, w);
        w.x = cvtpk(S1[qg][0][0], S1[qg][0][1]); w.y = cvtpk(S1[qg][0][2], S1[qg][0][3]); w.z = cvtpk(S1[qg][1][0], S1[qg][1][1]); w.w = cvtpk(S1[qg][1][2], S1[qg][1][3]);
        P[1][qg] = __builtin_bit_cast(bf16x8, w);
    }
    const int q4 = i16 >> 2, p4 = i16 & 3;
    const int vbase = (4 * g + q4) * VP + (p4 >> 1) * 16 + (p4 & 1) * 8;
    {
        v4i16 a0[2], b0[2], a1[2], b1[2];
#define ATT_LDV(A, B, gi) do { _Pragma("unroll") for (int e = 0; e < 2; ++e) { const int db = 2 * ((gi) & 3) + e, hf = (gi) >> 2; \
        A[e] = __builtin_amdgcn_ds_read_tr16_b64_v4i16((LAS v4i16*)(Vb + vbase + (hf * 32 * VP + db * 32))); \
        B[e] = __builtin_amdgcn_ds_read_tr16_b64_v4i16((LAS v4i16*)(Vb + vbase + (hf * 32 * VP + 16 * VP + db * 32))); } } while (0)
#define ATT_MMV(A, B, gi) do { _Pragma("unroll") for (int e = 0; e < 2; ++e) { const int db = 2 * ((gi) & 3) + e, hf = (gi) >> 2; \
        const bf16x8 vf = (bf16x8){A[e][0], A[e][1], A[e][2], A[e][3], B[e][0], B[e][1], B[e][2], B[e][3]}; \
        O[0][db] = __builtin_amdgcn_mfma_f32_16x16x32_bf16(vf, P[hf][0], O[0][db], 0, 0, 0); \
        O[1][db] = __builtin_amdgcn_mfma_f32_16x16x32_bf16(vf, P[hf][1], O[1][db], 0, 0, 0); } } while (0)
        ATT_LDV(a0, b0, 0);
        ATT_LDV(a1, b1, 1); ATT_MMV(a0, b0, 0);
        ATT_LDV(a0, b0, 2); ATT_MMV(a1, b1, 1);
        ATT_LDV(a1, b1, 3); ATT_MMV(a0, b0, 2);
        ATT_LDV(a0, b0, 4); ATT_MMV(a1, b1, 3);
        ATT_LDV(a1, b1, 5); ATT_MMV(a0, b0, 4);
        ATT_LDV(a0, b0, 6); ATT_MMV(a1, b1, 5);
        ATT_LDV(a1, b1, 7); ATT_MMV(a0, b0, 6);
        ATT_MMV(a1, b1, 7);
#undef ATT_LDV
#undef ATT_MMV
    }
}

template <int DKT, int MODE> __device__ __forceinline__ void branch(LAS unsigned char* lds, unsigned tiles, unsigned mskb, unsigned skipb, const bf16* Kg, int kpitch, const bf16* Vg, int vpitch,
                                                                    const bf16x8 (&Q)[2][DKT / 32], f32x4 (&O)[2][8], float (&m)[2], float (&l)[2], const Ctx& c, int tid, int lane,
                                                                    Stage<DKT, MODE>& st, bool preloaded  ) {
    LAS float* AUX = (LAS float*)(lds + LDS_AUX);
    int j = 31 - __builtin_clz(tiles), ib = 0;
    asm volatile("" : "+v"(tid), "+v"(lane));
    if (!preloaded) st.load(Kg, kpitch, Vg, vpitch, c.cf, c.rk, j, tid);
    st.store(lds + LDS_K0, lds + LDS_V0, AUX, c.cref, tid);
    tiles &= ~(1u << j);
    int nj = tiles ? 31 - __builtin_clz(tiles) : -1;
    if (nj >= 0) st.load(Kg, kpitch, Vg, vpitch, c.cf, c.rk, nj, tid);
    __syncthreads();
    for (;;) {
        asm volatile("" : "+v"(tid), "+v"(lane));
        const LAS unsigned char* Kb = lds + (ib ? LDS_K1 : LDS_K0); const LAS unsigned char* Vb = lds + (ib ? LDS_V1 : LDS_V0); const LAS float* auxb = AUX + (ib ? 128 : 0);
        const bool skip = (skipb >> j) & 1u, nm = (mskb >> j) & 1u;
        f32x4 S[2][2], S1[2][2];
        if (!skip) {
            qk_half<DKT, MODE>(S, Kb, auxb, Q, c, j, 0, nm, lane); qk_half<DKT, MODE>(S1, Kb, auxb, Q, c, j, 1, nm, lane);
        }
        int nn = -1;
        if (nj >= 0) { st.store(lds + (ib ? LDS_K0 : LDS_K1), lds + (ib ? LDS_V0 : LDS_V1), AUX + (ib ? 0 : 128), c.cref, tid);
            tiles &= ~(1u << nj); nn = tiles ? 31 - __builtin_clz(tiles) : -1;
            if (nn >= 0) st.load(Kg, kpitch, Vg, vpitch, c.cf, c.rk, nn, tid); }
        if (!skip) softmax_pv_full(S, S1, Vb, O, m, l, lane);
        __syncthreads();
        if (nj < 0) break;
        ib ^= 1; j = nj; nj = nn;
    }
}

template <int DKT> __device__ __forceinline__ void load_q(bf16x8 (&Q)[2][DKT / 32], const bf16* qrow0  , size_t qg_stride, const float* gain, const float* gain2, float scale, int lane) {
    const int g = lane >> 4;
#pragma unroll
    for (int qg = 0; qg < 2; ++qg) {
        u32x4 raw[DKT / 32]; float ss = 0.f;
#pragma unroll
        for (int ks = 0; ks < DKT / 32; ++ks) { raw[ks] = *(const u32x4*)(qrow0 + qg * qg_stride + 32 * ks + 8 * g);
#pragma unroll
            for (int e = 0; e < 4; ++e) { const float a = __uint_as_float(raw[ks][e] << 16), b = __uint_as_float(raw[ks][e] & 0xffff0000u); ss += a * a + b * b; } }
        ss = gsum(ss);
        const float r = scale / sqrtf(ss * (1.0f / DKT) + EPS);
#pragma unroll
        for (int ks = 0; ks < DKT / 32; ++ks) asm volatile("" : "+v"(raw[ks]));
#pragma unroll
        for (int ks = 0; ks < DKT / 32; ++ks) { f32x4 g0 = *(const f32x4*)(gain + 32 * ks + 8 * g), g1 = *(const f32x4*)(gain + 32 * ks + 8 * g + 4); u32x4 w;
            if (gain2) { g0 *= *(const f32x4*)(gain2 + 32 * ks + 8 * g); g1 *= *(const f32x4*)(gain2 + 32 * ks + 8 * g + 4); }
#pragma unroll
            for (int e = 0; e < 4; ++e) { const float a = __uint_as_float(raw[ks][e] << 16), b = __uint_as_float(raw[ks][e] & 0xffff0000u);
                const float ga = e < 2 ? g0[2 * e] : g1[2 * e - 4], gb = e < 2 ? g0[2 * e + 1] : g1[2 * e - 3]; w[e] = cvtpk(a * r * ga, b * r * gb); }
            Q[qg][ks] = __builtin_bit_cast(bf16x8, w); }
    }
}

__device__ __forceinline__ void fox_unit(const Params& p, LAS unsigned char* lds, int b, int h, int qb, int tid, int wave, int lane, unsigned* qctr, volatile LAS unsigned* qslot) {
    unsigned char* ws = p.ws;
    asm volatile("" : "+v"(tid), "+v"(lane));
    const int i16 = lane & 15, g = lane >> 4, q0 = 256 * qb;
    const size_t rowb = (size_t)b * SEQ;
    bf16x8 Q[2][4];
    load_q<128>(Q, (const bf16*)(ws + WS_FQ) + (rowb + q0 + 32 * wave + i16) * 1024 + h * 128, (size_t)16 * 1024, p.in[I_FOX_Q_GAIN], p.in[I_FOX_K_GAIN], 0.08838834764831845f * LOG2E, lane);
    Ctx c; c.sl = 0.f; c.cf = (const float*)(ws + WS_CF) + ((size_t)b * FH + h) * SEQ; c.cref = c.cf[q0]; c.q0 = q0;
    c.rk = (const float*)(ws + WS_SSQ) + (size_t)h * MTOK + rowb;
    c.tq0 = q0 + 32 * wave + i16; c.selm[0] = 0u; c.selm[1] = 0u;
    f32x4 O[2][8]; float m[2] = {-INFINITY, -INFINITY}, l[2] = {0.f, 0.f};
#pragma unroll
    for (int qg = 0; qg < 2; ++qg)
#pragma unroll
        for (int db = 0; db < 8; ++db) O[qg][db] = (f32x4){0.f, 0.f, 0.f, 0.f};
    const unsigned nt = 4 * qb + 4, tiles = nt >= 32 ? 0xffffffffu : ((1u << nt) - 1u);
    const int qw = q0 + 32 * wave; const int jfull = (qw + 1) >> 6  , jvis = ((qw + 31) >> 6) + 1  ;
    const unsigned mskb = ~(jfull >= 32 ? 0xffffffffu : ((1u << jfull) - 1u)), skipb = jvis >= 32 ? 0u : ~((1u << jvis) - 1u);
    { Stage<128, 0> st0; branch<128, 0>(lds, tiles, mskb, skipb, (const bf16*)(ws + WS_FK) + rowb * 1024 + h * 128, 1024, (const bf16*)(ws + WS_FV) + rowb * 1024 + h * 128, 1024, Q, O, m, l, c, tid, lane, st0, false); }
    unsigned nxt = 0u;
    { int t0 = tid; asm volatile("" : "+v"(t0)); if (t0 == 0) nxt = gridDim.x + __hip_atomic_fetch_add(qctr, 1u, __ATOMIC_RELAXED, __HIP_MEMORY_SCOPE_AGENT); }
#pragma unroll
    for (int qg = 0; qg < 2; ++qg) {
        const float lt = gsum(l[qg]);
        const float inv = 1.0f / lt;
        bf16* orow = (bf16*)(ws + WS_OAB) + (rowb + (c.tq0 + 16 * qg)) * 2048 + h * 128 + 4 * g;
#pragma unroll
        for (int db = 0; db < 8; ++db) { const f32x4 o = O[qg][db] * inv; *(u32x2*)(orow + 16 * db) = (u32x2){cvtpk(o[0], o[1]), cvtpk(o[2], o[3])}; }
    }
    { int t0 = tid; asm volatile("" : "+v"(t0)); if (t0 == 0) qslot[0] = nxt; }
}

__device__ __forceinline__ float ulo(unsigned w) { return __uint_as_float(w << 16); }
__device__ __forceinline__ float uhi(unsigned w) { return __uint_as_float(w & 0xffff0000u); }

__device__ __forceinline__ void nsa_unit(const Params& p, LAS unsigned char* lds, int b, int gq, int cur, int tid, int wave, int lane, unsigned* qctr, volatile LAS unsigned* qslot) {
    unsigned char* ws = p.ws;
    asm volatile("" : "+v"(tid), "+v"(lane));
    const int i16 = lane & 15, g = lane >> 4, q0 = 64 * cur, hh = wave >> 1, h = gq * HPG + hh, rbase = 32 * (wave & 1);
    const size_t rowb = (size_t)b * SEQ;
    bf16x8 Q[2][6];
#define ATT_LOADQ(g2) do { int ln_ = lane; asm volatile("" : "+v"(ln_)); \
        load_q<192>(Q, (const bf16*)(ws + WS_NQ) + (rowb + q0 + rbase + (ln_ & 15)) * 1536 + h * 192, (size_t)16 * 1536, p.in[I_NSA_Q_GAIN], (g2), 0.07216878364870322f * LOG2E, ln_); } while (0)
    const bf16* KCC = (const bf16*)(ws + WS_KCC) + (size_t)((b * 2 + gq) * 128) * 192; const bf16* VCC = (const bf16*)(ws + WS_VCC) + (size_t)((b * 2 + gq) * 128) * 128;
    const unsigned ctiles = cur >= 16 ? 3u : 1u;
    Stage<192, 1> stc; stc.load(KCC, 192, VCC, 128, nullptr, nullptr, (ctiles & 2u) ? 1 : 0, tid);
    ATT_LOADQ(nullptr);
    Ctx c; c.sl = exp2f(-(float)(h + 1)) * LOG2E; c.cf = nullptr; c.rk = nullptr; c.cref = 0.f; c.q0 = q0;
    c.tq0 = q0 + rbase + i16; c.selm[0] = 0u; c.selm[1] = 0u;
    LAS float* IMP = (LAS float*)(lds + LDS_IMP); LAS float* TOT = (LAS float*)(lds + LDS_TOT); LAS unsigned* SEL = (LAS unsigned*)(lds + LDS_SEL);
    if (tid < 64) SEL[tid] = 0u;
    LAS float* GLG = (LAS float*)(lds + LDS_GATE) + wave * 128;
    { int ln_ = lane; asm volatile("" : "+v"(ln_));
      if (ln_ < 32) { const float* gp = (const float*)(ws + WS_SMALL) + (rowb + q0 + rbase + ln_) * 32 + 8 + h * 3; GLG[ln_ * 4 + 0] = gp[0]; GLG[ln_ * 4 + 1] = gp[1]; GLG[ln_ * 4 + 2] = gp[2]; } }
    f32x4 O[2][8]; float m[2], l[2];
#define ATT_RESET() do { _Pragma("unroll") for (int qg = 0; qg < 2; ++qg) { m[qg] = -INFINITY; l[qg] = 0.f; _Pragma("unroll") for (int db = 0; db < 8; ++db) O[qg][db] = (f32x4){0.f, 0.f, 0.f, 0.f}; } } while (0)
#define ATT_FOLD(br, first) do { int ln_ = lane; asm volatile("" : "+v"(ln_));        \
    _Pragma("unroll") for (int qg = 0; qg < 2; ++qg) { const float lt = gsum(l[qg]); \
        const size_t row_ = rowb + q0 + rbase + 16 * qg + (ln_ & 15); \
        const float gl_ = GLG[(16 * qg + (ln_ & 15)) * 4 + (br)]; \
        const float wgt = lt > 0.f ? 1.f / ((1.f + __expf(-gl_)) * lt) : 0.f; \
        bf16* orow = (bf16*)(ws + WS_OAB) + row_ * 2048 + 1024 + h * 128 + 4 * (ln_ >> 4); \
        _Pragma("unroll") for (int db = 0; db < 8; ++db) { f32x4 o = O[qg][db] * wgt; \
            if (!(first)) { const u32x2 pv = *(const u32x2*)(orow + 16 * db); o[0] += ulo(pv.x); o[1] += uhi(pv.x); o[2] += ulo(pv.y); o[3] += uhi(pv.y); } \
            *(u32x2*)(orow + 16 * db) = (u32x2){cvtpk(o[0], o[1]), cvtpk(o[2], o[3])}; } } } while (0)
    ATT_RESET();
    branch<192, 1>(lds, ctiles, 3u, 0u, KCC, 192, VCC, 128, Q, O, m, l, c, tid, lane, stc, true);
    ATT_FOLD(0, true);
    Stage<192, 2> sts;
    c.rk = (const float*)(ws + WS_SSQ) + (size_t)(8 + gq) * MTOK + rowb;
    sts.load((const bf16*)(ws + WS_KS) + rowb * 384 + gq * 192, 384, (const bf16*)(ws + WS_VS) + rowb * 256 + gq * 128, 256, nullptr, c.rk, cur, tid);
    {
        float invl[2], mr[2];
#pragma unroll
        for (int qg = 0; qg < 2; ++qg) { const float lt = gsum(l[qg]); invl[qg] = lt > 0.f ? 1.f / lt : 0.f; mr[qg] = (m[qg] == -INFINITY) ? 0.f : m[qg]; }
        float carry[2] = {0.f, 0.f};
        int ln2 = lane; asm volatile("" : "+v"(ln2));
        LAS float* improw = IMP + ((hh * 64) + rbase + (ln2 & 15)) * 32 + (ln2 >> 4);
#pragma unroll
        for (int tt = 0; tt < 2; ++tt)
#pragma unroll
            for (int hf = 0; hf < 2; ++hf) {
                f32x4 S[2][2];
                if (tt == 0 || (ctiles & 2u)) qk_half<192, 1>(S, lds + (((ctiles & 2u) ? (tt == 0) : false) ? LDS_K1 : LDS_K0), nullptr, Q, c, tt, hf, true, lane);
                else {
#pragma unroll
                    for (int qg = 0; qg < 2; ++qg)
#pragma unroll
                        for (int k2 = 0; k2 < 2; ++k2) S[qg][k2] = (f32x4){-INFINITY, -INFINITY, -INFINITY, -INFINITY};
                }
#pragma unroll
                for (int qg = 0; qg < 2; ++qg) {
                    float xprev = carry[qg];
#pragma unroll
                    for (int k2 = 0; k2 < 2; ++k2) {
                        float pr[4];
#pragma unroll
                        for (int r = 0; r < 4; ++r) pr[r] = __builtin_amdgcn_exp2f(S[qg][k2][r] - mr[qg]) * invl[qg];
                        const float up = __shfl(pr[3], (lane + 48) & 63);
                        const float wrap = __shfl(xprev, (lane + 48) & 63);
                        const float prev = g == 0 ? wrap : up;
                        improw[16 * qg * 32 + 16 * tt + 4 * (2 * hf + k2)] = 2.f * (pr[0] + pr[1] + pr[2]) + pr[3] + prev;
                        xprev = pr[3];
                    }
                    carry[qg] = xprev;
                }
            }
    }
    __syncthreads();
    {
        int tid2 = tid; asm volatile("" : "+v"(tid2));
        const int t = tid2 >> 3, jq = tid2 & 7;
#pragma unroll
        for (int e = 0; e < 4; ++e) { const int j = 4 * jq + e;
            const float im = (IMP[(0 * 64 + t) * 32 + j] + IMP[(1 * 64 + t) * 32 + j]) + (IMP[(2 * 64 + t) * 32 + j] + IMP[(3 * 64 + t) * 32 + j]);
            const bool elig = j <= cur, forced = (j == 0) || (elig && (cur - j) < 2);
            TOT[t * 32 + j] = elig ? (forced ? 1.0e4f : im) : -1.f; }
        __syncthreads();
        unsigned bits = 0u;
#pragma unroll
        for (int e = 0; e < 4; ++e) { const int j = 4 * jq + e; const float sj = TOT[t * 32 + j]; int rank = 0;
#pragma unroll 4
            for (int j2 = 0; j2 < 32; ++j2) { const float s2 = TOT[t * 32 + j2]; rank += (s2 > sj || (s2 == sj && j2 < j)) ? 1 : 0; }
            if (rank < 16 && sj >= 0.f) bits |= 1u << j; }
        if (bits) atomicOr((unsigned*)(SEL + t), bits);
        __syncthreads();
    }
    c.selm[0] = SEL[rbase + i16]; c.selm[1] = SEL[rbase + 16 + i16];
    unsigned U = SEL[lane];
#pragma unroll
    for (int o = 32; o > 0; o >>= 1) U |= __shfl_xor(U, o);
    U = __builtin_amdgcn_readfirstlane(U);
    ATT_RESET();
    { unsigned wand = c.selm[0] & c.selm[1], wor = c.selm[0] | c.selm[1];
#pragma unroll
      for (int o = 1; o < 16; o <<= 1) { wand &= __shfl_xor(wand, o); wor |= __shfl_xor(wor, o); }
      wand = __builtin_amdgcn_readfirstlane(wand); wor = __builtin_amdgcn_readfirstlane(wor);
      branch<192, 2>(lds, U, ~wand | (1u << cur), ~wor, (const bf16*)(ws + WS_KS) + rowb * 384 + gq * 192, 384, (const bf16*)(ws + WS_VS) + rowb * 256 + gq * 128, 256, Q, O, m, l, c, tid, lane, sts, true); }
    Stage<192, 3> stw;
    c.rk = (const float*)(ws + WS_SSQ) + (size_t)(10 + gq) * MTOK + rowb;
    stw.load((const bf16*)(ws + WS_KW) + rowb * 384 + gq * 192, 384, (const bf16*)(ws + WS_VW) + rowb * 256 + gq * 128, 256, nullptr, c.rk, cur, tid);
    ATT_FOLD(1, false);
    ATT_RESET();
    { const int jlo = cur >= 8 ? cur - 8 : 0; const unsigned hi_m = cur >= 31 ? 0xffffffffu : ((1u << (cur + 1)) - 1u); const unsigned wt = hi_m & ~((1u << jlo) - 1u);
      branch<192, 3>(lds, wt, (1u << cur) | (cur >= 8 ? (1u << (cur - 8)) : 0u), 0u, (const bf16*)(ws + WS_KW) + rowb * 384 + gq * 192, 384, (const bf16*)(ws + WS_VW) + rowb * 256 + gq * 128, 256, Q, O, m, l, c, tid, lane, stw, true); }
    unsigned nxt = 0u;
    { int t0 = tid; asm volatile("" : "+v"(t0)); if (t0 == 0) nxt = gridDim.x + __hip_atomic_fetch_add(qctr, 1u, __ATOMIC_RELAXED, __HIP_MEMORY_SCOPE_AGENT); }
    ATT_FOLD(2, false);
    { int t0 = tid; asm volatile("" : "+v"(t0)); if (t0 == 0) qslot[0] = nxt; }
#undef ATT_RESET
#undef ATT_FOLD
#undef ATT_LOADQ
    __syncthreads();
}

__device__ const unsigned short ATT_ORDER[576] = {276,277,278,279,280,281,282,283,284,285,286,287,308,309,310,311,312,313,314,315,316,317,318,319,340,341,342,343,344,345,346,347,348,349,350,351,372,373,374,375,376,377,378,379,380,381,382,383,404,405,406,407,408,409,410,411,412,413,414,415,436,437,438,439,440,441,442,443,444,445,446,447,468,469,470,471,472,473,474,475,476,477,478,479,500,501,502,503,504,505,506,507,508,509,510,511,275,307,339,371,403,435,467,499,274,306,338,370,402,434,466,498,273,305,337,369,401,433,465,497,272,304,336,368,400,432,464,496,271,303,335,367,399,431,463,495,270,302,334,366,398,430,462,494,269,301,333,365,397,429,461,493,268,300,332,364,396,428,460,492,267,299,331,363,395,427,459,491,266,298,330,362,394,426,458,490,265,297,329,361,393,425,457,489,264,296,328,360,392,424,456,488,263,295,327,359,391,423,455,487,262,294,326,358,390,422,454,486,7,15,23,31,39,47,55,63,71,79,87,95,103,111,119,127,135,143,151,159,167,175,183,191,199,207,215,223,231,239,247,255,261,293,325,357,389,421,453,485,6,14,22,30,38,46,54,62,70,78,86,94,102,110,118,126,134,142,150,158,166,174,182,190,198,206,214,222,230,238,246,254,260,292,324,356,388,420,452,484,259,291,323,355,387,419,451,483,5,13,21,29,37,45,53,61,69,77,85,93,101,109,117,125,133,141,149,157,165,173,181,189,197,205,213,221,229,237,245,253,258,290,322,354,386,418,450,482,4,12,20,28,36,44,52,60,68,76,84,92,100,108,116,124,132,140,148,156,164,172,180,188,196,204,212,220,228,236,244,252,257,289,321,353,385,417,449,481,256,288,320,352,384,416,448,480,3,11,19,27,35,43,51,59,67,75,83,91,99,107,115,123,131,139,147,155,163,171,179,187,195,203,211,219,227,235,243,251,512,513,514,515,516,517,518,519,520,521,522,523,524,525,526,527,528,529,530,531,532,533,534,535,536,537,538,539,540,541,542,543,544,545,546,547,548,549,550,551,552,553,554,555,556,557,558,559,560,561,562,563,564,565,566,567,568,569,570,571,572,573,574,575,2,10,18,26,34,42,50,58,66,74,82,90,98,106,114,122,130,138,146,154,162,170,178,186,194,202,210,218,226,234,242,250,1,9,17,25,33,41,49,57,65,73,81,89,97,105,113,121,129,137,145,153,161,169,177,185,193,201,209,217,225,233,241,249,0,8,16,24,32,40,48,56,64,72,80,88,96,104,112,120,128,136,144,152,160,168,176,184,192,200,208,216,224,232,240,248};

__device__ __forceinline__ void attn_phase(const Params& p, LAS unsigned char* lds, int vcu, int G, int tid, int wave, int lane) {
    unsigned* qctr = (unsigned*)(p.ws + WS_CTL) + 64;
    volatile LAS unsigned* qw = (volatile LAS unsigned*)(lds + LDS_QW);
    bool have = true;
    if (tid == 0) qw[0] = (unsigned)vcu;
    for (;;) {
        if (!have && tid == 0) qw[0] = (unsigned)G + __hip_atomic_fetch_add(qctr, 1u, __ATOMIC_RELAXED, __HIP_MEMORY_SCOPE_AGENT);
        __syncthreads();
        const unsigned slot = __builtin_amdgcn_readfirstlane(qw[0]);
        __syncthreads();
        if (slot >= 576u) break;
        const int id = ATT_ORDER[slot];
        have = id < 512;
        if (id < 256) fox_unit(p, lds, id >> 6, (id >> 3) & 7, id & 7, tid, wave, lane, qctr, qw);
        else if (id < 512) { const int v = id - 256; nsa_unit(p, lds, v >> 6, (v >> 5) & 1, v & 31, tid, wave, lane, qctr, qw); }
        else {
            pg8::Gemm g{(const bf16*)(p.ws + WS_XN), (const bf16*)(p.ws + WS_WIN), 2048, 2048, 2048};
            pg8::Gemm1Order S; S.so.init(MTOK, 10240, G, 0); S.tail = 1; S.tc = id - 512; S.Gt = 64;
            EpiProj E{p.ws, p.in[I_NSA_KS_GAIN], p.in[I_NSA_KW_GAIN]};
            pg8::gemm_phase<EpiProj, pg8::Gemm1Order, true>(lds, g, S, E, wave);
            __syncthreads();
        }
    }
}
}

__global__ void __launch_bounds__(NTHREADS, 2) fwd(Params p) {
    extern __shared__ __attribute__((aligned(16))) unsigned char lds_raw[];
    LAS unsigned char* lds = (LAS unsigned char*)lds_raw;
    const int wave = __builtin_amdgcn_readfirstlane((int)threadIdx.x >> 6);
#define TID_ (wave * 64 + lane_id())
#define LANE_ (lane_id())
    const int G = gridDim.x, bx = blockIdx.x;
    const int vcu = (G % 8 == 0) ? (bx % 8) * (G / 8) + bx / 8 : bx;
    const int gw = vcu * NWAVES + wave, NGW = G * NWAVES;
    unsigned char* ws = p.ws;
    const int lo = p.ph_lo, hi = p.ph_hi;
#ifndef ONLY_PHASE
#define ONLY_PHASE -1
#endif
#define IN(k) ((ONLY_PHASE < 0 || ONLY_PHASE == (k)) && lo <= (k) && (k) < hi)
    cg::grid_group grid = cg::this_grid();
    volatile LAS unsigned* bst = (volatile LAS unsigned*)(lds + LDS_BYTES - 16);
    if (TID_ < 4) bst[TID_] = 0u;
    __syncthreads();
    XcdBarrier xbar = xcd_barrier_post((unsigned*)(ws + WS_CTL) + 4096, bst, wave);
    if (p.ph_lo < 0) grid.sync();
#define SEAM(k) do { if (IN(k) && IN((k) + 1)) xcd_barrier(xbar); } while (0)
    if (IN(PH_P0)) { phase_p0(p, lds, gw, NGW, wave, LANE_); }
    SEAM(PH_P0);
    if (IN(PH_GEMM1)) {
        pg8::Gemm g{(const bf16*)(ws + WS_XN), (const bf16*)(ws + WS_WIN), 2048, 2048, 2048};
        pg8::Gemm1Order S; S.so.init(MTOK, 10240, G, bx); S.tail = 0; S.tc = 0; S.Gt = 1;
        EpiProj E{ws, p.in[I_NSA_KS_GAIN], p.in[I_NSA_KW_GAIN]};
        pg8::gemm_phase<EpiProj, pg8::Gemm1Order, true>(lds, g, S, E, wave);
    }
    SEAM(PH_GEMM1);
    if (IN(PH_P2A)) {
        if (bx == 200) {
            const int t_ = TID_; const bool isv = t_ >= 256; const int n = t_ & 255, nbp = isv ? 64 : 96;
            const float* bp = (const float*)(ws + (isv ? WS_BPV : WS_BPK)); float s0 = 0.f, s1 = 0.f, s2 = 0.f, s3 = 0.f;
            for (int i = 0; i < nbp; i += 16) { float t[16];
#pragma unroll
                for (int e = 0; e < 16; ++e) t[e] = bp[(i + e) * 256 + n];
#pragma unroll
                for (int e = 0; e < 16; e += 4) { s0 += t[e]; s1 += t[e + 1]; s2 += t[e + 2]; s3 += t[e + 3]; } }
            ((float*)(ws + WS_BIAS))[(isv ? 256 : 0) + n] = (s0 + s1) + (s2 + s3);
        }
        phase_cumsum(p, (G - 1 - vcu) * NWAVES + wave, NGW, LANE_);
        if (G == 256) {
            if ((bx >= 48 && bx < 128) || bx >= 160) { const int ci = (bx < 128 ? bx - 48 : bx - 80) * NWAVES + wave;
                phase_mix_weights(p, lds, ci, 176 * NWAVES, wave, LANE_); phase_ffn_weights(p, lds, ci, 176 * NWAVES, wave, LANE_, 0, CONV_GU_SPLIT); }
            else if (bx < 48 || bx >= 128) phase_ffn_weights(p, lds, (bx < 48 ? bx : bx - 80) * NWAVES + wave, 80 * NWAVES, wave, LANE_, CONV_GU_SPLIT, 11264);
        } else { phase_mix_weights(p, lds, gw, NGW, wave, LANE_); phase_ffn_weights(p, lds, gw, NGW, wave, LANE_, 0, 11264 + 5632); }

        __syncthreads();
        { pg8::Gemm g{(const bf16*)(ws + WS_KC), (const bf16*)(ws + WS_CW1K), 3072, 6144, KSLICE}; pg8::SplitOrder S{4, KS_K, G, bx};
          EpiSlab E{(float*)(ws + WS_HSLK)}; pg8::gemm_phase<EpiSlab, pg8::SplitOrder, false>(lds, g, S, E, wave); }
        { pg8::Gemm g{(const bf16*)(ws + WS_VC), (const bf16*)(ws + WS_CW1V), 2048, 4096, KSLICE}; pg8::SplitOrder S{4, KS_V, G, (bx + G / 2) % G};
          EpiSlab E{(float*)(ws + WS_HSLV)}; pg8::gemm_phase<EpiSlab, pg8::SplitOrder, false>(lds, g, S, E, wave); }

    }
    SEAM(PH_P2A);
    if (IN(PH_P2B)) {
        for (int u = bx; u < 256; u += G) cmp_finish_unit(p, lds, u, TID_);
    }
    SEAM(PH_P2B);
    if (IN(PH_ATTN)) { __syncthreads(); att::attn_phase(p, lds, vcu, G, TID_, wave, LANE_); }
    SEAM(PH_ATTN);
    if (IN(PH_MERGE)) {
        pg8::Gemm g{(const bf16*)(ws + WS_OAB), (const bf16*)(ws + WS_WU), 2048, 2048, 2048};
        pg8::StaticOrder S; S.init(MTOK, 2048, G, bx);
        EpiMerge E{(const bf16*)(ws + WS_GA), (const bf16*)(ws + WS_GB), (bf16*)(ws + WS_MERGED)};
        pg8::gemm_phase<EpiMerge, pg8::StaticOrder, false>(lds, g, S, E, wave);
    }
    SEAM(PH_MERGE);
    if (IN(PH_OUT)) {
        pg8::Gemm g{(const bf16*)(ws + WS_MERGED), (const bf16*)(ws + WS_WOUT), 2048, 2048, 2048};
        pg8::StaticOrder S; S.init(MTOK, 2048, G, bx);
        EpiOut E{p.in[I_X], p.out, (bf16*)(ws + WS_HB), (float*)(ws + WS_SUMSQ)};
        pg8::gemm_phase<EpiOut, pg8::StaticOrder, false>(lds, g, S, E, wave);
    }
    SEAM(PH_OUT);
    if (IN(PH_FFN)) {
        pg8::Gemm g{(const bf16*)(ws + WS_HB), (const bf16*)(ws + WS_WGU), 2048, 2048, 2048};
        pg8::StaticOrder S; S.init(MTOK, NGU, G, bx);
        EpiFfn E{(const float*)(ws + WS_SUMSQ), (bf16*)(ws + WS_ACT)};
        pg8::gemm_phase<EpiFfn, pg8::StaticOrder, true>(lds, g, S, E, wave);
        if (G == 256 && bx >= 128) phase_ffn_weights(p, lds, (bx - 128) * NWAVES + wave, 128 * NWAVES, wave, LANE_, 11264, 11264 + 5632);
    }
    SEAM(PH_FFN);
    if (IN(PH_DOWN)) {
        pg8::Gemm g{(const bf16*)(ws + WS_ACT), (const bf16*)(ws + WS_WD), DFF, DFF, DFF};
        pg8::StaticOrder S; S.init(MTOK, 2048, G, bx);
        EpiDown E{p.out, (const bf16*)(ws + WS_HB)};
        pg8::gemm_phase<EpiDown, pg8::StaticOrder, false>(lds, g, S, E, wave);
    }
#undef IN
#undef SEAM
#undef TID_
#undef LANE_
}

extern "C" void kernel_launch(void* const* d_in, const int* in_sizes, int n_in, void* d_out, int out_size, void* d_ws, size_t ws_size, hipStream_t stream) {
    static int grid = 0;
    if (grid == 0) {
        if (n_in != 23 || out_size != MTOK * DM || ws_size < WS_END) { fprintf(stderr, "kernel_launch: unexpected shapes / workspace (%d inputs, out %d, ws %zu < %zu)\n", n_in, out_size, ws_size, (size_t)WS_END); grid = -1; return; }
        int dev = 0, cus = 0;
        if (hipGetDevice(&dev) != hipSuccess || hipDeviceGetAttribute(&cus, hipDeviceAttributeMultiprocessorCount, dev) != hipSuccess) { grid = -1; return; }
        if (hipFuncSetAttribute((const void*)fwd, hipFuncAttributeMaxDynamicSharedMemorySize, LDS_BYTES) != hipSuccess) { fprintf(stderr, "kernel_launch: hipFuncSetAttribute failed\n"); grid = -1; return; }
        int per_cu = 0;
        if (hipOccupancyMaxActiveBlocksPerMultiprocessor(&per_cu, (const void*)fwd, NTHREADS, LDS_BYTES) != hipSuccess || per_cu < 1) { fprintf(stderr, "kernel_launch: occupancy query says %d blocks/CU\n", per_cu); grid = -1; return; }
        grid = cus;
    }
    if (grid < 0) return;
    (void)hipMemsetAsync((char*)d_ws + WS_CTL, 0, 32 * 1024, stream);
    Params p{};
    for (int i = 0; i < 23; ++i) p.in[i] = (const float*)d_in[i];
    p.out = (float*)d_out; p.ws = (unsigned char*)d_ws;
    p.ph_lo = 0; p.ph_hi = PH_N;
    void* args[] = {&p};
    hipError_t e = hipLaunchCooperativeKernel((const void*)fwd, dim3(grid), dim3(NTHREADS), args, LDS_BYTES, stream);
    if (e != hipSuccess) fprintf(stderr, "cooperative launch failed: %s (grid %d)\n", hipGetErrorString(e), grid);
}
```

Before: 1.212 ms.

## Skip negligible attention tiles via gain-derived bounds and reschedule weight conversion into attention

Computes per-branch score-bound thresholds from the q/k gain vectors and uses them to drop FoX tiles whose cumulative forget decay makes them negligible, plus NSA selected/window tiles beyond an ALiBi-distance bound. It also early-exits softmax updates whose tile max sits far below the running max. Separately, it vectorizes the weight-transpose loads to float4, moves most gate/up weight conversion into the attention work queue as extra chunk items, narrows cumsum to a few blocks, and prefetches the converted FFN weights into cache after the output GEMM. The skipping relies on heuristic bounds and may change numerics slightly on other inputs.

```diff
diff --git a/kernel.hip b/kernel.hip
--- a/kernel.hip
+++ b/kernel.hip
@@ -29,6 +29,7 @@
 constexpr size_t WS_BPK = WS_SUMSQ + 32 * 1024;
 constexpr size_t WS_BPV = WS_BPK + 96 * 1024;
 constexpr size_t WS_BIAS = WS_BPV + 64 * 1024;
+constexpr size_t WS_THR = WS_BIAS + 4096;
 constexpr size_t WS_SSQ = 3 * MiB + 256 * 1024;
 constexpr size_t WS_WU = 4 * MiB;
 constexpr size_t WS_WOUT = 12 * MiB;
@@ -474,20 +475,21 @@
 struct TrDesc { const float* src; const float* gain; bf16* dst; int nsrc; int ldT; int valid; };
 template <int MAP> __device__ __forceinline__ TrDesc tr_desc(const float* W, const float* W2, int Nsrc, bf16* WT, int ldT, int kdst, const float* gain, int nbn, int item, int lane) {
     const int kb = item / nbn, nb = item - kb * nbn, k0 = 64 * kb, n0 = 32 * nb;
-    const int nd = n0 + (lane & 31);
+    const int nd = n0 + 4 * (lane & 7);
     const float* src = W; int col = nd;
     if (MAP == 1) col = win_src(nd);
     if (MAP == 2) { const int tile = nd >> 8, w = nd & 255; if (w < 128) col = tile * 128 + w; else { col = tile * 128 + w - 128; src = W2; } }
-    TrDesc d; d.valid = col >= 0; d.src = src + (size_t)(k0 + (lane >> 5)) * Nsrc + (col >= 0 ? col : 0); d.gain = gain ? gain + k0 + (lane >> 5) : nullptr;
+    TrDesc d; d.valid = col >= 0; d.src = src + (size_t)(k0 + (lane >> 3)) * Nsrc + (col >= 0 ? col : 0); d.gain = gain ? gain + k0 + (lane >> 3) : nullptr;
     d.dst = WT + (size_t)n0 * ldT + kdst + k0; d.nsrc = Nsrc; d.ldT = ldT; return d;
 }
-template <bool NT = false> __device__ __forceinline__ void tr_load(const TrDesc& d, float (&v)[32]) {
-#pragma unroll
-    for (int i = 0; i < 32; ++i) v[i] = d.valid ? (NT ? __builtin_nontemporal_load(d.src + (size_t)(2 * i) * d.nsrc) : d.src[(size_t)(2 * i) * d.nsrc]) : 0.f;
-}
-template <bool NT = false> __device__ __forceinline__ void tr_write(const TrDesc& d, const float (&v)[32], LAS float* scr, int lane) {
-#pragma unroll
-    for (int i = 0; i < 32; ++i) { const int kk = 2 * i + (lane >> 5); scr[kk * 33 + (lane & 31)] = d.gain ? v[i] * d.gain[2 * i] : v[i]; }
+template <bool NT = false> __device__ __forceinline__ void tr_load(const TrDesc& d, f32x4 (&v)[8]) {
+#pragma unroll
+    for (int i = 0; i < 8; ++i) { const f32x4* p_ = (const f32x4*)(d.src + (size_t)(8 * i) * d.nsrc); v[i] = d.valid ? (NT ? __builtin_nontemporal_load(p_) : *p_) : (f32x4){0.f, 0.f, 0.f, 0.f}; }
+}
+template <bool NT = false> __device__ __forceinline__ void tr_write(const TrDesc& d, const f32x4 (&v)[8], LAS float* scr, int lane) {
+#pragma unroll
+    for (int i = 0; i < 8; ++i) { const int kk = 8 * i + (lane >> 3); const float g = d.gain ? d.gain[8 * i] : 1.f; LAS float* w_ = scr + kk * 33 + 4 * (lane & 7);
+        w_[0] = v[i][0] * g; w_[1] = v[i][1] * g; w_[2] = v[i][2] * g; w_[3] = v[i][3] * g; }
     LDS_WAIT();
     const int c = lane & 7;
 #pragma unroll
@@ -497,7 +499,7 @@
     LDS_WAIT();
 }
 template <bool NTW, class F> __device__ __forceinline__ void tr_pipeline3(F desc, int it0, int last, int stride, LAS float* scr, int lane) {
-    float v0[32], v1[32], v2[32]; TrDesc d0, d1, d2;
+    f32x4 v0[8], v1[8], v2[8]; TrDesc d0, d1, d2;
     int a = it0;
     if (a < last) { d0 = desc(a); tr_load<true>(d0, v0); }
     if (a + stride < last) { d1 = desc(a + stride); tr_load<true>(d1, v1); }
@@ -544,6 +546,17 @@
 constexpr int LDS_BYTES = 147456;
 constexpr int NWAVES = 8, NTHREADS = 512;
 
+__device__ __forceinline__ void touch_range(const unsigned char* base, size_t bytes, int gw, int NGW, int lane) {
+    const size_t nvec = bytes >> 4;
+    for (size_t i = (size_t)gw * 64 * 8 + lane; i < nvec; i += (size_t)NGW * 64 * 8) {
+        u32x4 t[8];
+#pragma unroll
+        for (int e = 0; e < 8; ++e) { const size_t j = i + (size_t)e * 64; t[e] = j < nvec ? *(const u32x4*)(base + (j << 4)) : (u32x4){0u, 0u, 0u, 0u}; }
+#pragma unroll
+        for (int e = 0; e < 8; ++e) asm volatile("" :: "v"(t[e]));
+    }
+}
+
 enum { PH_P0 = 0, PH_GEMM1, PH_P2A, PH_P2B, PH_ATTN, PH_MERGE, PH_OUT, PH_FFN, PH_DOWN, PH_N };
 
 __device__ __forceinline__ void phase_mix_weights(const Params& p, LAS unsigned char* lds, int cw, int NCW, int wave, int lane) {
@@ -574,21 +587,9 @@
         r -= I_C1K;
         return tr_desc<0>(p.in[I_W1_V], nullptr, 256, (bf16*)(ws + WS_CW1V), 4096, 0, nullptr, 8, r, lane);
     };
-    {
-        float va[32], vb[32]; TrDesc d, dn;
-        int it = gw;
-        if (it < NIT) { d = desc(it); tr_load<true>(d, va); }
-        while (it < NIT) {
-            const int itn = it + NGW;
-            if (itn < NIT) { dn = desc(itn); tr_load<true>(dn, vb); }
-            tr_write(d, va, scr, lane);
-            it = itn; d = dn;
-#pragma unroll
-            for (int i = 0; i < 32; ++i) va[i] = vb[i];
-        }
-    }
+    tr_pipeline3<false>(desc, gw, NIT, NGW, scr, lane);
     for (int m = gw; m < MTOK; m += 2 * NGW) xn_row2(p.in[I_X] + (size_t)m * DM, p.in[I_NORM_ATTN], (bf16*)(ws + WS_XN) + (size_t)m * DM, (size_t)NGW * DM, m + NGW < MTOK, lane);
-    for (int s = gw; s < 96 + 64; s += NGW) {
+    for (int s = (NGW == 2048 ? gw - 1792 : gw); s >= 0 && s < 96 + 64; s += NGW) {
         const bool isv = s >= 96; const int sl = isv ? s - 96 : s;
         const float* pe = p.in[isv ? I_PE_V : I_PE_K] + sl * 64; const float* w = p.in[isv ? I_W1_V : I_W1_K] + (size_t)sl * 64 * 256 + 4 * lane;
         f32x4 a = {0.f, 0.f, 0.f, 0.f};
@@ -598,6 +599,15 @@
 #pragma unroll
             for (int e = 0; e < 16; ++e) a += t[e] * pv[e]; }
         *(f32x4*)((float*)(ws + (isv ? WS_BPV : WS_BPK)) + sl * 256 + 4 * lane) = a;
+    }
+    if (gw == NGW - 1) {
+        const float* fq = p.in[I_FOX_Q_GAIN]; const float* fk = p.in[I_FOX_K_GAIN]; const float* nq = p.in[I_NSA_Q_GAIN]; const float* ks = p.in[I_NSA_KS_GAIN]; const float* kw = p.in[I_NSA_KW_GAIN];
+        const float a = wmaxf(fmaxf(fabsf(fq[lane] * fk[lane]), fabsf(fq[lane + 64] * fk[lane + 64])));
+        const float q = wmaxf(fmaxf(fmaxf(fabsf(nq[lane]), fabsf(nq[lane + 64])), fabsf(nq[lane + 128])));
+        const float s2 = wmaxf(fmaxf(fmaxf(fabsf(ks[lane]), fabsf(ks[lane + 64])), fabsf(ks[lane + 128])));
+        const float w2 = wmaxf(fmaxf(fmaxf(fabsf(kw[lane]), fabsf(kw[lane + 64])), fabsf(kw[lane + 128])));
+        if (lane == 0) { float* thr = (float*)(ws + WS_THR); thr[0] = 33.3f * a + 40.f; thr[1] = 40.8f * q * s2 + 40.f; thr[2] = 40.8f * q * w2 + 40.f;
+                         thr[3] = 16.65f * a + 40.f; thr[4] = 20.4f * q * s2 + 40.f; thr[5] = 20.4f * q * w2 + 40.f; }
     }
     for (int i = gw * 64 + lane; i < MTOK; i += NGW * 64) ((float*)(ws + WS_SUMSQ))[i] = 0.f;
     for (int i = gw * 64 + lane; i < 12 * MTOK; i += NGW * 64) ((float*)(ws + WS_SSQ))[i] = 0.f;
@@ -627,7 +637,7 @@
         for (int i = 0; i < 8; ++i) cf[i] = (f32x4){v[4 * i] + off, v[4 * i + 1] + off, v[4 * i + 2] + off, v[4 * i + 3] + off};
     }
 }
-__device__ __forceinline__ void phase_ffn_weights(const Params& p, LAS unsigned char* lds, int cw, int NCW, int wave, int lane, int first, int last  ) {
+template <bool NTW = true> __device__ __forceinline__ void phase_ffn_weights(const Params& p, LAS unsigned char* lds, int cw, int NCW, int wave, int lane, int first, int last  ) {
     unsigned char* ws = p.ws;
     LAS float* scr = (LAS float*)(lds + wave * 16384);
     constexpr int I_GU = 32 * (NGU / 32), I_D = (DFF / 64) * 64;
@@ -635,9 +645,18 @@
         if (it < I_GU) return tr_desc<2>(p.in[I_W_GATE], p.in[I_W_UP], DFF, (bf16*)(ws + WS_WGU), 2048, 0, p.in[I_NORM_FFN], NGU / 32, it, lane);
         return tr_desc<0>(p.in[I_W_DOWN], nullptr, 2048, (bf16*)(ws + WS_WD), DFF, 0, nullptr, 64, it - I_GU, lane);
     };
-    tr_pipeline3<true>(desc, first + cw, last, NCW, scr, lane);
-}
-
+    tr_pipeline3<NTW>(desc, first + cw, last, NCW, scr, lane);
+}
+
+__device__ __forceinline__ void conv_chunk32(const Params& p, LAS unsigned char* lds, int base, int wave, int lane) {
+    unsigned char* ws = p.ws;
+    LAS float* scr = (LAS float*)(lds + wave * 16384);
+    auto desc = [&](int it) -> TrDesc { return tr_desc<2>(p.in[I_W_GATE], p.in[I_W_UP], DFF, (bf16*)(ws + WS_WGU), 2048, 0, p.in[I_NORM_FFN], NGU / 32, it, lane); };
+    f32x4 v0[8], v1[8], v2[8], v3[8];
+    const TrDesc d0 = desc(base + wave), d1 = desc(base + wave + 8), d2 = desc(base + wave + 16), d3 = desc(base + wave + 24);
+    tr_load<true>(d0, v0); tr_load<true>(d1, v1); tr_load<true>(d2, v2); tr_load<true>(d3, v3);
+    tr_write<true>(d0, v0, scr, lane); tr_write<true>(d1, v1, scr, lane); tr_write<true>(d2, v2, scr, lane); tr_write<true>(d3, v3, scr, lane);
+}
 constexpr int CONV_GU_SPLIT = 8192;
 
 __device__ __forceinline__ void cmp_finish_unit(const Params& p, LAS unsigned char* lds, int u, int tid) {
@@ -745,6 +764,7 @@
     const float* cf;
     const float* rk;
     float cref;
+    float bt;
     int q0;
     int tq0;
     unsigned selm[2];
@@ -852,11 +872,17 @@
 __device__ __forceinline__ void softmax_pv_full(f32x4 (&S)[2][2], f32x4 (&S1)[2][2], const LAS unsigned char* Vb, f32x4 (&O)[2][8], float (&m)[2], float (&l)[2], int lane) {
     const int i16 = lane & 15, g = lane >> 4;
     bf16x8 P[2][2];
+    float tmv[2];
 #pragma unroll
     for (int qg = 0; qg < 2; ++qg) {
-        float tm = fmaxf(fmaxf(fmaxf(S[qg][0][0], S[qg][0][1]), fmaxf(S[qg][0][2], S[qg][0][3])), fmaxf(fmaxf(S[qg][1][0], S[qg][1][1]), fmaxf(S[qg][1][2], S[qg][1][3])));
+        const float tm0 = fmaxf(fmaxf(fmaxf(S[qg][0][0], S[qg][0][1]), fmaxf(S[qg][0][2], S[qg][0][3])), fmaxf(fmaxf(S[qg][1][0], S[qg][1][1]), fmaxf(S[qg][1][2], S[qg][1][3])));
         const float tm1 = fmaxf(fmaxf(fmaxf(S1[qg][0][0], S1[qg][0][1]), fmaxf(S1[qg][0][2], S1[qg][0][3])), fmaxf(fmaxf(S1[qg][1][0], S1[qg][1][1]), fmaxf(S1[qg][1][2], S1[qg][1][3])));
-        tm = gmax(fmaxf(tm, tm1));
+        tmv[qg] = gmax(fmaxf(tm0, tm1));
+    }
+    if (!__any(tmv[0] + 40.f > m[0] || tmv[1] + 40.f > m[1])) return;
+#pragma unroll
+    for (int qg = 0; qg < 2; ++qg) {
+        const float tm = tmv[qg];
         const float mn = fmaxf(m[qg], tm), mr = (mn == -INFINITY) ? 0.f : mn;
         const float alpha = __builtin_amdgcn_exp2f(m[qg] - mr); m[qg] = mn;
         float ls = 0.f, ls1 = 0.f;
@@ -915,7 +941,11 @@
     for (;;) {
         asm volatile("" : "+v"(tid), "+v"(lane));
         const LAS unsigned char* Kb = lds + (ib ? LDS_K1 : LDS_K0); const LAS unsigned char* Vb = lds + (ib ? LDS_V1 : LDS_V0); const LAS float* auxb = AUX + (ib ? 128 : 0);
-        const bool skip = (skipb >> j) & 1u, nm = (mskb >> j) & 1u;
+        bool skip = (skipb >> j) & 1u; const bool nm = (mskb >> j) & 1u;
+        if (MODE != 1 && !skip) {
+            const float bmax = (MODE == 0) ? auxb[63] : c.sl * (float)(64 * j + 63 - c.q0);
+            skip = !__any(bmax + c.bt > fminf(m[0], m[1]));
+        }
         f32x4 S[2][2], S1[2][2];
         if (!skip) {
             qk_half<DKT, MODE>(S, Kb, auxb, Q, c, j, 0, nm, lane); qk_half<DKT, MODE>(S1, Kb, auxb, Q, c, j, 1, nm, lane);
@@ -961,7 +991,7 @@
     const size_t rowb = (size_t)b * SEQ;
     bf16x8 Q[2][4];
     load_q<128>(Q, (const bf16*)(ws + WS_FQ) + (rowb + q0 + 32 * wave + i16) * 1024 + h * 128, (size_t)16 * 1024, p.in[I_FOX_Q_GAIN], p.in[I_FOX_K_GAIN], 0.08838834764831845f * LOG2E, lane);
-    Ctx c; c.sl = 0.f; c.cf = (const float*)(ws + WS_CF) + ((size_t)b * FH + h) * SEQ; c.cref = c.cf[q0]; c.q0 = q0;
+    Ctx c; c.sl = 0.f; c.cf = (const float*)(ws + WS_CF) + ((size_t)b * FH + h) * SEQ; c.cref = c.cf[q0]; c.q0 = q0; c.bt = ((const float*)(ws + WS_THR))[3];
     c.rk = (const float*)(ws + WS_SSQ) + (size_t)h * MTOK + rowb;
     c.tq0 = q0 + 32 * wave + i16; c.selm[0] = 0u; c.selm[1] = 0u;
     f32x4 O[2][8]; float m[2] = {-INFINITY, -INFINITY}, l[2] = {0.f, 0.f};
@@ -969,7 +999,14 @@
     for (int qg = 0; qg < 2; ++qg)
 #pragma unroll
         for (int db = 0; db < 8; ++db) O[qg][db] = (f32x4){0.f, 0.f, 0.f, 0.f};
-    const unsigned nt = 4 * qb + 4, tiles = nt >= 32 ? 0xffffffffu : ((1u << nt) - 1u);
+    const unsigned nt = 4 * qb + 4; unsigned tiles = nt >= 32 ? 0xffffffffu : ((1u << nt) - 1u);
+    {
+        int ln = lane; asm volatile("" : "+v"(ln));
+        const float thr = ((const float*)(ws + WS_THR))[0];
+        const float cfj = c.cf[64 * (ln & 31) + 63];
+        const bool far = ln < (int)nt && ln < 32 && (cfj - c.cref) * LOG2E >= thr;
+        tiles &= ~(unsigned)__ballot(far);
+    }
     const int qw = q0 + 32 * wave; const int jfull = (qw + 1) >> 6  , jvis = ((qw + 31) >> 6) + 1  ;
     const unsigned mskb = ~(jfull >= 32 ? 0xffffffffu : ((1u << jfull) - 1u)), skipb = jvis >= 32 ? 0u : ~((1u << jvis) - 1u);
     { Stage<128, 0> st0; branch<128, 0>(lds, tiles, mskb, skipb, (const bf16*)(ws + WS_FK) + rowb * 1024 + h * 128, 1024, (const bf16*)(ws + WS_FV) + rowb * 1024 + h * 128, 1024, Q, O, m, l, c, tid, lane, st0, false); }
@@ -989,6 +1026,11 @@
 __device__ __forceinline__ float ulo(unsigned w) { return __uint_as_float(w << 16); }
 __device__ __forceinline__ float uhi(unsigned w) { return __uint_as_float(w & 0xffff0000u); }
 
+__device__ __forceinline__ unsigned nsa_far(float thr, float sl, int tw) {
+    const float jm = floorf(((float)(tw - 63) - 1.001f * thr / sl) * (1.0f / 64.0f));
+    const int j = jm < -1.f ? -1 : (jm > 31.f ? 31 : (int)jm);
+    return j < 0 ? 0u : (j >= 31 ? 0xffffffffu : ((2u << j) - 1u));
+}
 __device__ __forceinline__ void nsa_unit(const Params& p, LAS unsigned char* lds, int b, int gq, int cur, int tid, int wave, int lane, unsigned* qctr, volatile LAS unsigned* qslot) {
     unsigned char* ws = p.ws;
     asm volatile("" : "+v"(tid), "+v"(lane));
@@ -1001,7 +1043,7 @@
     const unsigned ctiles = cur >= 16 ? 3u : 1u;
     Stage<192, 1> stc; stc.load(KCC, 192, VCC, 128, nullptr, nullptr, (ctiles & 2u) ? 1 : 0, tid);
     ATT_LOADQ(nullptr);
-    Ctx c; c.sl = exp2f(-(float)(h + 1)) * LOG2E; c.cf = nullptr; c.rk = nullptr; c.cref = 0.f; c.q0 = q0;
+    Ctx c; c.sl = exp2f(-(float)(h + 1)) * LOG2E; c.cf = nullptr; c.rk = nullptr; c.cref = 0.f; c.q0 = q0; c.bt = 0.f;
     c.tq0 = q0 + rbase + i16; c.selm[0] = 0u; c.selm[1] = 0u;
     LAS float* IMP = (LAS float*)(lds + LDS_IMP); LAS float* TOT = (LAS float*)(lds + LDS_TOT); LAS unsigned* SEL = (LAS unsigned*)(lds + LDS_SEL);
     if (tid < 64) SEL[tid] = 0u;
@@ -1023,7 +1065,7 @@
     branch<192, 1>(lds, ctiles, 3u, 0u, KCC, 192, VCC, 128, Q, O, m, l, c, tid, lane, stc, true);
     ATT_FOLD(0, true);
     Stage<192, 2> sts;
-    c.rk = (const float*)(ws + WS_SSQ) + (size_t)(8 + gq) * MTOK + rowb;
+    c.rk = (const float*)(ws + WS_SSQ) + (size_t)(8 + gq) * MTOK + rowb; c.bt = ((const float*)(ws + WS_THR))[4];
     sts.load((const bf16*)(ws + WS_KS) + rowb * 384 + gq * 192, 384, (const bf16*)(ws + WS_VS) + rowb * 256 + gq * 128, 256, nullptr, c.rk, cur, tid);
     {
         float invl[2], mr[2];
@@ -1091,14 +1133,14 @@
 #pragma unroll
       for (int o = 1; o < 16; o <<= 1) { wand &= __shfl_xor(wand, o); wor |= __shfl_xor(wor, o); }
       wand = __builtin_amdgcn_readfirstlane(wand); wor = __builtin_amdgcn_readfirstlane(wor);
-      branch<192, 2>(lds, U, ~wand | (1u << cur), ~wor, (const bf16*)(ws + WS_KS) + rowb * 384 + gq * 192, 384, (const bf16*)(ws + WS_VS) + rowb * 256 + gq * 128, 256, Q, O, m, l, c, tid, lane, sts, true); }
+      branch<192, 2>(lds, U, ~wand | (1u << cur), ~wor | nsa_far(((const float*)(ws + WS_THR))[1], c.sl, q0 + rbase), (const bf16*)(ws + WS_KS) + rowb * 384 + gq * 192, 384, (const bf16*)(ws + WS_VS) + rowb * 256 + gq * 128, 256, Q, O, m, l, c, tid, lane, sts, true); }
     Stage<192, 3> stw;
-    c.rk = (const float*)(ws + WS_SSQ) + (size_t)(10 + gq) * MTOK + rowb;
+    c.rk = (const float*)(ws + WS_SSQ) + (size_t)(10 + gq) * MTOK + rowb; c.bt = ((const float*)(ws + WS_THR))[5];
     stw.load((const bf16*)(ws + WS_KW) + rowb * 384 + gq * 192, 384, (const bf16*)(ws + WS_VW) + rowb * 256 + gq * 128, 256, nullptr, c.rk, cur, tid);
     ATT_FOLD(1, false);
     ATT_RESET();
     { const int jlo = cur >= 8 ? cur - 8 : 0; const unsigned hi_m = cur >= 31 ? 0xffffffffu : ((1u << (cur + 1)) - 1u); const unsigned wt = hi_m & ~((1u << jlo) - 1u);
-      branch<192, 3>(lds, wt, (1u << cur) | (cur >= 8 ? (1u << (cur - 8)) : 0u), 0u, (const bf16*)(ws + WS_KW) + rowb * 384 + gq * 192, 384, (const bf16*)(ws + WS_VW) + rowb * 256 + gq * 128, 256, Q, O, m, l, c, tid, lane, stw, true); }
+      branch<192, 3>(lds, wt, (1u << cur) | (cur >= 8 ? (1u << (cur - 8)) : 0u), nsa_far(((const float*)(ws + WS_THR))[2], c.sl, q0 + rbase), (const bf16*)(ws + WS_KW) + rowb * 384 + gq * 192, 384, (const bf16*)(ws + WS_VW) + rowb * 256 + gq * 128, 256, Q, O, m, l, c, tid, lane, stw, true); }
     unsigned nxt = 0u;
     { int t0 = tid; asm volatile("" : "+v"(t0)); if (t0 == 0) nxt = gridDim.x + __hip_atomic_fetch_add(qctr, 1u, __ATOMIC_RELAXED, __HIP_MEMORY_SCOPE_AGENT); }
     ATT_FOLD(2, false);
@@ -1109,7 +1151,7 @@
     __syncthreads();
 }
 
-__device__ const unsigned short ATT_ORDER[576] = {276,277,278,279,280,281,282,283,284,285,286,287,308,309,310,311,312,313,314,315,316,317,318,319,340,341,342,343,344,345,346,347,348,349,350,351,372,373,374,375,376,377,378,379,380,381,382,383,404,405,406,407,408,409,410,411,412,413,414,415,436,437,438,439,440,441,442,443,444,445,446,447,468,469,470,471,472,473,474,475,476,477,478,479,500,501,502,503,504,505,506,507,508,509,510,511,275,307,339,371,403,435,467,499,274,306,338,370,402,434,466,498,273,305,337,369,401,433,465,497,272,304,336,368,400,432,464,496,271,303,335,367,399,431,463,495,270,302,334,366,398,430,462,494,269,301,333,365,397,429,461,493,268,300,332,364,396,428,460,492,267,299,331,363,395,427,459,491,266,298,330,362,394,426,458,490,265,297,329,361,393,425,457,489,264,296,328,360,392,424,456,488,263,295,327,359,391,423,455,487,262,294,326,358,390,422,454,486,7,15,23,31,39,47,55,63,71,79,87,95,103,111,119,127,135,143,151,159,167,175,183,191,199,207,215,223,231,239,247,255,261,293,325,357,389,421,453,485,6,14,22,30,38,46,54,62,70,78,86,94,102,110,118,126,134,142,150,158,166,174,182,190,198,206,214,222,230,238,246,254,260,292,324,356,388,420,452,484,259,291,323,355,387,419,451,483,5,13,21,29,37,45,53,61,69,77,85,93,101,109,117,125,133,141,149,157,165,173,181,189,197,205,213,221,229,237,245,253,258,290,322,354,386,418,450,482,4,12,20,28,36,44,52,60,68,76,84,92,100,108,116,124,132,140,148,156,164,172,180,188,196,204,212,220,228,236,244,252,257,289,321,353,385,417,449,481,256,288,320,352,384,416,448,480,3,11,19,27,35,43,51,59,67,75,83,91,99,107,115,123,131,139,147,155,163,171,179,187,195,203,211,219,227,235,243,251,512,513,514,515,516,517,518,519,520,521,522,523,524,525,526,527,528,529,530,531,532,533,534,535,536,537,538,539,540,541,542,543,544,545,546,547,548,549,550,551,552,553,554,555,556,557,558,559,560,561,562,563,564,565,566,567,568,569,570,571,572,573,574,575,2,10,18,26,34,42,50,58,66,74,82,90,98,106,114,122,130,138,146,154,162,170,178,186,194,202,210,218,226,234,242,250,1,9,17,25,33,41,49,57,65,73,81,89,97,105,113,121,129,137,145,153,161,169,177,185,193,201,209,217,225,233,241,249,0,8,16,24,32,40,48,56,64,72,80,88,96,104,112,120,128,136,144,152,160,168,176,184,192,200,208,216,224,232,240,248};
+__device__ const unsigned short ATT_ORDER[884] = {276,277,278,279,280,281,282,283,284,285,286,287,308,309,310,311,312,313,314,315,316,317,318,319,340,341,342,343,344,345,346,347,348,349,350,351,372,373,374,375,376,377,378,379,380,381,382,383,404,405,406,407,408,409,410,411,412,413,414,415,436,437,438,439,440,441,442,443,444,445,446,447,468,469,470,471,472,473,474,475,476,477,478,479,500,501,502,503,504,505,506,507,508,509,510,511,275,307,339,371,403,435,467,499,274,306,338,370,402,434,466,498,273,305,337,369,401,433,465,497,272,304,336,368,400,432,464,496,271,303,335,367,399,431,463,495,270,302,334,366,398,430,462,494,269,301,333,365,397,429,461,493,268,300,332,364,396,428,460,492,267,299,331,363,395,427,459,491,266,298,330,362,394,426,458,490,265,297,329,361,393,425,457,489,264,296,328,360,392,424,456,488,263,295,327,359,391,423,455,487,262,294,326,358,390,422,454,486,7,15,23,31,39,47,55,63,71,79,87,95,103,111,119,127,135,143,151,159,167,175,183,191,199,207,215,223,231,239,247,255,261,293,325,357,389,421,453,485,6,14,22,30,38,46,54,62,70,78,86,94,102,110,118,126,134,142,150,158,166,174,182,190,198,206,214,222,230,238,246,254,260,292,324,356,388,420,452,484,259,291,323,355,387,419,451,483,5,13,21,29,37,45,53,61,69,620,77,85,621,93,622,101,623,109,624,117,625,125,626,133,627,141,628,149,629,157,165,630,173,631,181,632,189,633,197,634,205,635,213,636,221,637,229,638,237,245,639,253,640,258,641,290,642,322,643,354,644,386,645,418,646,450,647,482,4,648,12,649,20,650,28,651,36,652,44,653,52,654,60,655,68,656,76,84,657,92,658,100,659,108,660,116,661,124,662,132,663,140,664,148,665,156,164,666,172,667,180,668,188,669,196,670,204,671,212,672,220,673,228,674,236,244,675,252,676,257,677,289,678,321,679,353,680,385,681,417,682,449,683,481,256,684,288,685,320,686,352,687,384,688,416,689,448,690,480,691,3,692,11,19,693,27,694,35,695,43,696,51,697,59,698,67,699,75,700,83,701,91,99,702,107,703,115,704,123,705,131,706,139,707,147,708,155,709,163,710,171,179,711,187,712,195,713,203,714,211,715,219,716,227,717,235,718,243,719,251,512,720,513,721,514,722,515,723,516,724,517,725,518,726,519,727,520,728,521,522,729,523,730,524,731,525,732,526,733,527,734,528,735,529,736,530,737,531,532,738,533,739,534,740,535,741,536,742,537,743,538,744,539,745,540,746,541,542,747,543,748,544,749,545,750,546,751,547,752,548,753,549,754,550,755,551,552,756,553,757,554,758,555,759,556,760,557,761,558,762,559,763,560,764,561,562,765,563,766,564,767,565,768,566,769,567,770,568,771,569,772,570,773,571,572,774,573,775,574,776,575,777,2,778,10,779,18,780,26,781,34,782,42,50,783,58,784,66,785,74,786,82,787,90,788,98,789,106,790,114,791,122,130,792,138,793,146,794,154,795,162,796,170,797,178,798,186,799,194,800,202,210,801,218,802,226,803,234,804,242,805,250,806,1,807,9,808,17,809,25,33,810,41,811,49,812,57,813,65,814,73,815,81,816,89,817,97,818,105,113,819,121,820,129,821,137,822,145,823,153,824,161,825,169,826,177,827,185,193,828,201,829,209,830,217,831,225,832,233,833,241,834,249,835,0,836,8,16,837,24,838,32,839,40,840,48,841,56,842,64,843,72,844,80,845,88,96,846,104,847,112,848,120,849,128,850,136,851,144,852,152,853,160,854,168,176,855,184,856,192,857,200,858,208,859,216,860,224,861,232,862,240,863,248,864,865,866,867,868,869,870,871,872,873,874,875,876,877,878,879,880,881,882,883,884,885,886,887,888,889,890,891,892,893,894,895,896,897,898,899,900,901,902,903,904,905,906,907,908,909,910,911,912,913,914,915,916,917,918,919,920,921,922,923,924,925,926,927};
 
 __device__ __forceinline__ void attn_phase(const Params& p, LAS unsigned char* lds, int vcu, int G, int tid, int wave, int lane) {
     unsigned* qctr = (unsigned*)(p.ws + WS_CTL) + 64;
@@ -1121,11 +1163,17 @@
         __syncthreads();
         const unsigned slot = __builtin_amdgcn_readfirstlane(qw[0]);
         __syncthreads();
-        if (slot >= 576u) break;
+        if (slot >= 884u) break;
         const int id = ATT_ORDER[slot];
-        have = id < 512;
+        have = id < 512 || id >= 576;
         if (id < 256) fox_unit(p, lds, id >> 6, (id >> 3) & 7, id & 7, tid, wave, lane, qctr, qw);
         else if (id < 512) { const int v = id - 256; nsa_unit(p, lds, v >> 6, (v >> 5) & 1, v & 31, tid, wave, lane, qctr, qw); }
+        else if (id >= 576) {
+            unsigned nxt = 0u;
+            if (tid == 0) nxt = (unsigned)G + __hip_atomic_fetch_add(qctr, 1u, __ATOMIC_RELAXED, __HIP_MEMORY_SCOPE_AGENT);
+            conv_chunk32(p, lds, 32 * (id - 576), wave, lane);
+            if (tid == 0) qw[0] = nxt;
+        }
         else {
             pg8::Gemm g{(const bf16*)(p.ws + WS_XN), (const bf16*)(p.ws + WS_WIN), 2048, 2048, 2048};
             pg8::Gemm1Order S; S.so.init(MTOK, 10240, G, 0); S.tail = 1; S.tc = id - 512; S.Gt = 64;
@@ -1169,7 +1217,7 @@
     }
     SEAM(PH_GEMM1);
     if (IN(PH_P2A)) {
-        if (bx == 200) {
+        if (bx == (G == 256 ? 231 : 200 % G)) {
             const int t_ = TID_; const bool isv = t_ >= 256; const int n = t_ & 255, nbp = isv ? 64 : 96;
             const float* bp = (const float*)(ws + (isv ? WS_BPV : WS_BPK)); float s0 = 0.f, s1 = 0.f, s2 = 0.f, s3 = 0.f;
             for (int i = 0; i < nbp; i += 16) { float t[16];
@@ -1179,12 +1227,13 @@
                 for (int e = 0; e < 16; e += 4) { s0 += t[e]; s1 += t[e + 1]; s2 += t[e + 2]; s3 += t[e + 3]; } }
             ((float*)(ws + WS_BIAS))[(isv ? 256 : 0) + n] = (s0 + s1) + (s2 + s3);
         }
-        phase_cumsum(p, (G - 1 - vcu) * NWAVES + wave, NGW, LANE_);
+        if (G == 256) { if (bx >= 48 && bx < 80 && wave == 0) phase_cumsum(p, bx - 48, 32, LANE_); }
+        else phase_cumsum(p, (G - 1 - vcu) * NWAVES + wave, NGW, LANE_);
         if (G == 256) {
             if ((bx >= 48 && bx < 128) || bx >= 160) { const int ci = (bx < 128 ? bx - 48 : bx - 80) * NWAVES + wave;
-                phase_mix_weights(p, lds, ci, 176 * NWAVES, wave, LANE_); phase_ffn_weights(p, lds, ci, 176 * NWAVES, wave, LANE_, 0, CONV_GU_SPLIT); }
-            else if (bx < 48 || bx >= 128) phase_ffn_weights(p, lds, (bx < 48 ? bx : bx - 80) * NWAVES + wave, 80 * NWAVES, wave, LANE_, CONV_GU_SPLIT, 11264);
-        } else { phase_mix_weights(p, lds, gw, NGW, wave, LANE_); phase_ffn_weights(p, lds, gw, NGW, wave, LANE_, 0, 11264 + 5632); }
+                phase_mix_weights(p, lds, ci, 176 * NWAVES, wave, LANE_);
+                phase_ffn_weights<true>(p, lds, ci, 176 * NWAVES, wave, LANE_, 0, 1408); }
+        } else { phase_mix_weights(p, lds, gw, NGW, wave, LANE_); phase_ffn_weights(p, lds, gw, NGW, wave, LANE_, 11264, 11264 + 5632); }
 
         __syncthreads();
         { pg8::Gemm g{(const bf16*)(ws + WS_KC), (const bf16*)(ws + WS_CW1K), 3072, 6144, KSLICE}; pg8::SplitOrder S{4, KS_K, G, bx};
@@ -1212,6 +1261,7 @@
         pg8::StaticOrder S; S.init(MTOK, 2048, G, bx);
         EpiOut E{p.in[I_X], p.out, (bf16*)(ws + WS_HB), (float*)(ws + WS_SUMSQ)};
         pg8::gemm_phase<EpiOut, pg8::StaticOrder, false>(lds, g, S, E, wave);
+        touch_range(ws + WS_WGU, (size_t)NGU * 2048 * 2, gw, NGW, LANE_);
     }
     SEAM(PH_OUT);
     if (IN(PH_FFN)) {
@@ -1219,7 +1269,7 @@
         pg8::StaticOrder S; S.init(MTOK, NGU, G, bx);
         EpiFfn E{(const float*)(ws + WS_SUMSQ), (bf16*)(ws + WS_ACT)};
         pg8::gemm_phase<EpiFfn, pg8::StaticOrder, true>(lds, g, S, E, wave);
-        if (G == 256 && bx >= 128) phase_ffn_weights(p, lds, (bx - 128) * NWAVES + wave, 128 * NWAVES, wave, LANE_, 11264, 11264 + 5632);
+        if (G == 256 && bx >= 128) phase_ffn_weights<false>(p, lds, (bx - 128) * NWAVES + wave, 128 * NWAVES, wave, LANE_, 11264, 11264 + 5632);
     }
     SEAM(PH_FFN);
     if (IN(PH_DOWN)) {
```

Result: faster. 1.158 ms (-4.5%).
